# Kernel tuning notes

Hardware: AMD Instinct MI355X
Metric: run time of the kernel (lower is better)

Reference implementation:

```python
"""Two consecutive layers of a hybrid diffusion / flow-matching backbone over latent tokens.

Layer i uses token mixer (i mod 2): layer 0 = differential attention with 2-D axial rotary
positions, layer 1 = bidirectional RG-LRU recurrent block. Every layer is a macaron sandwich
(half-step SwiGLU FFN, token mixer, half-step SwiGLU FFN), each sub-layer adaLN-modulated from
SiLU(c) (latent tokens) or SiLU(c_ctx) (context tokens) and closed by DeepNorm post-LayerNorm
x <- LN(alpha*x + gate*sublayer(modulate(x))). Context tokens are an un-noised prefix sharing
all layer weights; they only read context, latent tokens read context + latent.

Inputs: x (BATCH, SEQ, D_MODEL), c (BATCH, D_MODEL), ctx (BATCH, CTX_LEN, D_MODEL), c_ctx (D_MODEL,),
plus per-layer weights (stacked along a leading layer axis). Output: (BATCH, SEQ, D_MODEL).
"""
import math
import jax
import jax.numpy as jnp
from jax import lax

D_MODEL = 2048
BATCH = 8
SEQ = 4096
DEPTH = 2

GRID_W = 64
CTX_LEN = 256
N_MIXERS = 2
N_ATTN_LAYERS = (DEPTH + N_MIXERS - 1) // N_MIXERS
N_LRU_LAYERS = DEPTH // N_MIXERS
N_SUBLAYERS = 3
DA_HEAD_DIM = 64
DA_HEADS = D_MODEL // (2 * DA_HEAD_DIM)
DA_V_DIM = 2 * DA_HEAD_DIM
Q_BLOCK = 128
ROPE_BASE = 10000.0
AXIS_ROT_DIM = DA_HEAD_DIM // 2
D_RNN = 2560
LRU_BLOCKS = 10
LRU_BLOCK_W = D_RNN // LRU_BLOCKS
CONV_W = 4
CONV_PAD_LEFT = 2
CONV_PAD_RIGHT = CONV_W - 1 - CONV_PAD_LEFT
LRU_C = 8.0
A_MIN = 0.9
A_MAX = 0.999
D_FF = 5632
FFN_RES_WEIGHT = 0.5
ALPHA = (2.0 * DEPTH) ** 0.25
BETA = (8.0 * DEPTH) ** -0.25
LN_EPS = 1e-6


def layer_norm(x, g, b):
    xf = x.astype(jnp.float32)
    mu = jnp.mean(xf, axis=-1, keepdims=True)
    var = jnp.mean(jnp.square(xf - mu), axis=-1, keepdims=True)
    y = (xf - mu) * lax.rsqrt(var + LN_EPS)
    return (y * g.astype(jnp.float32) + b.astype(jnp.float32)).astype(x.dtype)


def rms_norm(x, g):
    xf = x.astype(jnp.float32)
    y = xf * lax.rsqrt(jnp.mean(jnp.square(xf), axis=-1, keepdims=True) + LN_EPS)
    return (y * g.astype(jnp.float32)).astype(x.dtype)


def modulate(x, shift, scale):
    return x * (1 + scale) + shift


def split_mod(mod):
    return mod[..., 0, :, :], mod[..., 1, :, :], mod[..., 2, :, :]


def swiglu(u, w_gate, w_up, w_down):
    return (jax.nn.silu(u @ w_gate) * (u @ w_up)) @ w_down


def ffn_sublayer(x, mod, w_gate, w_up, w_down, g, b):
    shift, scale, gate = split_mod(mod)
    h = swiglu(modulate(x, shift, scale), w_gate, w_up, w_down)
    return layer_norm(ALPHA * x + FFN_RES_WEIGHT * gate * h, g, b)


def axial_rope_tables(n_tokens):
    rows = n_tokens // GRID_W
    row = jnp.repeat(jnp.arange(rows, dtype=jnp.float32), GRID_W)
    col = jnp.tile(jnp.arange(GRID_W, dtype=jnp.float32), rows)
    inv_freq = ROPE_BASE ** (-jnp.arange(0, AXIS_ROT_DIM, 2, dtype=jnp.float32) / AXIS_ROT_DIM)
    ang_r = row[:, None] * inv_freq[None, :]
    ang_c = col[:, None] * inv_freq[None, :]
    return jnp.cos(ang_r), jnp.sin(ang_r), jnp.cos(ang_c), jnp.sin(ang_c)


def _rope_1d(x, cos, sin):
    cos = cos[:, None, None, :].astype(x.dtype)
    sin = sin[:, None, None, :].astype(x.dtype)
    x1, x2 = jnp.split(x, 2, axis=-1)
    return jnp.concatenate([x1 * cos - x2 * sin, x1 * sin + x2 * cos], axis=-1)


def apply_axial_rope(x, tables):
    cos_r, sin_r, cos_c, sin_c = tables
    x_row, x_col = jnp.split(x, 2, axis=-1)
    return jnp.concatenate([_rope_1d(x_row, cos_r, sin_r), _rope_1d(x_col, cos_c, sin_c)], axis=-1)


def diff_attn_core(q, k, v, lam):
    s = jnp.einsum('bqhed,bkhed->bheqk', q * (DA_HEAD_DIM ** -0.5), k,
                   preferred_element_type=jnp.float32)
    p = jax.nn.softmax(s, axis=-1)
    a = p[:, :, 0] - lam * p[:, :, 1]
    return jnp.einsum('bhqk,bkhv->bqhv', a.astype(v.dtype), v)


def diff_attention(u, uc, w_qkv, w_o, lq1, lk1, lq2, lk2, subln_g, lambda_init, need_ctx):
    B, S, _ = u.shape
    f32 = jnp.float32
    lam = (jnp.exp(jnp.sum(lq1.astype(f32) * lk1.astype(f32)))
           - jnp.exp(jnp.sum(lq2.astype(f32) * lk2.astype(f32))) + lambda_init)

    def proj(t):
        n = t.shape[1]
        q, k, v = jnp.split(t @ w_qkv, 3, axis=-1)
        return (q.reshape(B, n, DA_HEADS, 2, DA_HEAD_DIM),
                k.reshape(B, n, DA_HEADS, 2, DA_HEAD_DIM),
                v.reshape(B, n, DA_HEADS, DA_V_DIM))

    def finish(o):
        o = rms_norm(o, subln_g) * (1.0 - lambda_init)
        return o.reshape(o.shape[0], o.shape[1], D_MODEL) @ w_o

    tables = axial_rope_tables(S)
    q, k, v = proj(u)
    q = apply_axial_rope(q, tables)
    k = apply_axial_rope(k, tables)
    qc, kc, vc = proj(uc)
    k_all = jnp.concatenate([kc, k], axis=1)
    v_all = jnp.concatenate([vc, v], axis=1)
    n_blk = S // Q_BLOCK
    q_blocks = jnp.moveaxis(q.reshape(B, n_blk, Q_BLOCK, DA_HEADS, 2, DA_HEAD_DIM), 1, 0)
    o = lax.map(lambda qb: diff_attn_core(qb, k_all, v_all, lam), q_blocks)
    o = jnp.moveaxis(o, 0, 1).reshape(B, S, DA_HEADS, DA_V_DIM)
    out = finish(o)
    out_c = finish(diff_attn_core(qc, kc, vc, lam)) if need_ctx else None
    return out, out_c


def depthwise_conv_centred(x, w, b):
    n = x.shape[1]
    xp = jnp.pad(x, ((0, 0), (CONV_PAD_LEFT, CONV_PAD_RIGHT), (0, 0)))
    y = xp[:, 0:n] * w[0]
    for j in range(1, CONV_W):
        y = y + xp[:, j:j + n] * w[j]
    return y + b


def block_diag_linear(x, w, b):
    xb = x.reshape(x.shape[0], x.shape[1], LRU_BLOCKS, LRU_BLOCK_W)
    y = jnp.einsum('bnhi,hij->bnhj', xb, w)
    return y.reshape(x.shape) + b


def rglru_coeffs(xr, w_a, b_a, w_i, b_i, a_param):
    f32 = jnp.float32
    r = jax.nn.sigmoid(block_diag_linear(xr, w_a, b_a)).astype(f32)
    i = jax.nn.sigmoid(block_diag_linear(xr, w_i, b_i)).astype(f32)
    log_a = -LRU_C * r * jax.nn.softplus(-a_param.astype(f32))
    a = jnp.exp(log_a)
    mult = jnp.sqrt(-jnp.expm1(2.0 * log_a))
    return a, mult * i * xr.astype(f32)


def _combine(left, right):
    a1, b1 = left
    a2, b2 = right
    return a1 * a2, a2 * b1 + b2


def linear_scan(a, b, h0, reverse):
    a_cum, b_cum = lax.associative_scan(_combine, (a, b), reverse=reverse, axis=1)
    if h0 is None:
        return b_cum
    return b_cum + a_cum * h0[:, None, :]


def rglru_mixer(u, uc, w_in, conv_w, conv_b, w_a, b_a, w_i, b_i, a_param, w_out, need_ctx):
    def branches(t):
        g, xr = jnp.split(t @ w_in, 2, axis=-1)
        return jax.nn.gelu(g), depthwise_conv_centred(xr, conv_w, conv_b)

    g, xr = branches(u)
    gc, xrc = branches(uc)
    h_lat = []
    h_ctx = []
    for d, rev in enumerate((False, True)):
        ac, bc = rglru_coeffs(xrc, w_a[d], b_a[d], w_i[d], b_i[d], a_param[d])
        hc = linear_scan(ac, bc, None, rev)
        h0 = hc[:, 0] if rev else hc[:, -1]
        a, b = rglru_coeffs(xr, w_a[d], b_a[d], w_i[d], b_i[d], a_param[d])
        h_lat.append(linear_scan(a, b, h0, rev))
        h_ctx.append(hc)
    out = ((h_lat[0] + h_lat[1]).astype(u.dtype) * g) @ w_out
    out_c = (((h_ctx[0] + h_ctx[1]).astype(uc.dtype) * gc) @ w_out) if need_ctx else None
    return out, out_c


def _normal(key, shape, scale):
    return jax.random.normal(key, shape, jnp.float32) * scale


def setup_inputs(seed: int = 0) -> dict:
    key = jax.random.key(seed)
    ks = jax.random.split(key, 28)
    D = D_MODEL
    a0 = jax.random.uniform(ks[25], (N_LRU_LAYERS, 2, D_RNN), jnp.float32, A_MIN, A_MAX)
    return {
        "x": _normal(ks[0], (BATCH, SEQ, D), 1.0),
        "c": _normal(ks[1], (BATCH, D), 1.0),
        "ctx": _normal(ks[2], (BATCH, CTX_LEN, D), 1.0),
        "c_ctx": _normal(ks[3], (D,), 1.0),
        "w_ada": _normal(ks[4], (DEPTH, D, N_SUBLAYERS * 3 * D), 0.5 * D ** -0.5),
        "b_ada": _normal(ks[5], (DEPTH, N_SUBLAYERS * 3 * D), 0.02),
        "ln_g": 1.0 + _normal(ks[6], (DEPTH, N_SUBLAYERS, D), 0.02),
        "ln_b": _normal(ks[7], (DEPTH, N_SUBLAYERS, D), 0.02),
        "ffn_w_gate": _normal(ks[8], (DEPTH, 2, D, D_FF), D ** -0.5),
        "ffn_w_up": _normal(ks[9], (DEPTH, 2, D, D_FF), D ** -0.5),
        "ffn_w_down": _normal(ks[10], (DEPTH, 2, D_FF, D), BETA * D_FF ** -0.5),
        "attn_w_qkv": _normal(ks[11], (N_ATTN_LAYERS, D, 3 * D), D ** -0.5),
        "attn_w_o": _normal(ks[12], (N_ATTN_LAYERS, D, D), BETA * D ** -0.5),
        "attn_lambda_q1": _normal(ks[13], (N_ATTN_LAYERS, DA_HEAD_DIM), 0.1),
        "attn_lambda_k1": _normal(ks[14], (N_ATTN_LAYERS, DA_HEAD_DIM), 0.1),
        "attn_lambda_q2": _normal(ks[15], (N_ATTN_LAYERS, DA_HEAD_DIM), 0.1),
        "attn_lambda_k2": _normal(ks[16], (N_ATTN_LAYERS, DA_HEAD_DIM), 0.1),
        "attn_subln_g": 1.0 + _normal(ks[17], (N_ATTN_LAYERS, DA_V_DIM), 0.02),
        "lru_w_in": _normal(ks[18], (N_LRU_LAYERS, D, 2 * D_RNN), D ** -0.5),
        "lru_conv_w": _normal(ks[19], (N_LRU_LAYERS, CONV_W, D_RNN), CONV_W ** -0.5),
        "lru_conv_b": _normal(ks[20], (N_LRU_LAYERS, D_RNN), 0.02),
        "lru_w_a": _normal(ks[21], (N_LRU_LAYERS, 2, LRU_BLOCKS, LRU_BLOCK_W, LRU_BLOCK_W), LRU_BLOCK_W ** -0.5),
        "lru_b_a": _normal(ks[22], (N_LRU_LAYERS, 2, D_RNN), 0.02),
        "lru_w_i": _normal(ks[23], (N_LRU_LAYERS, 2, LRU_BLOCKS, LRU_BLOCK_W, LRU_BLOCK_W), LRU_BLOCK_W ** -0.5),
        "lru_b_i": _normal(ks[24], (N_LRU_LAYERS, 2, D_RNN), 0.02),
        "lru_a_param": jnp.log(a0) - jnp.log1p(-a0),
        "lru_w_out": _normal(ks[26], (N_LRU_LAYERS, D_RNN, D), BETA * D_RNN ** -0.5),
    }


def reference(x, c, ctx, c_ctx, w_ada, b_ada, ln_g, ln_b, ffn_w_gate, ffn_w_up, ffn_w_down,
              attn_w_qkv, attn_w_o, attn_lambda_q1, attn_lambda_k1, attn_lambda_q2, attn_lambda_k2,
              attn_subln_g, lru_w_in, lru_conv_w, lru_conv_b, lru_w_a, lru_b_a, lru_w_i, lru_b_i,
              lru_a_param, lru_w_out):
    B, S, D = x.shape
    xc = ctx
    for i in range(DEPTH):
        need_ctx = i < DEPTH - 1
        m = (jax.nn.silu(c) @ w_ada[i] + b_ada[i]).reshape(B, N_SUBLAYERS, 3, 1, D)
        mc = (jax.nn.silu(c_ctx) @ w_ada[i] + b_ada[i]).reshape(N_SUBLAYERS, 3, 1, D)

        x = ffn_sublayer(x, m[:, 0], ffn_w_gate[i, 0], ffn_w_up[i, 0], ffn_w_down[i, 0], ln_g[i, 0], ln_b[i, 0])
        xc = ffn_sublayer(xc, mc[0], ffn_w_gate[i, 0], ffn_w_up[i, 0], ffn_w_down[i, 0], ln_g[i, 0], ln_b[i, 0])

        sh, sc, gt = split_mod(m[:, 1])
        shc, scc, gtc = split_mod(mc[1])
        u = modulate(x, sh, sc)
        uc = modulate(xc, shc, scc)
        j = i // N_MIXERS
        if i % N_MIXERS == 0:
            lambda_init = 0.8 - 0.6 * math.exp(-0.3 * i)
            o, oc = diff_attention(u, uc, attn_w_qkv[j], attn_w_o[j], attn_lambda_q1[j], attn_lambda_k1[j],
                                   attn_lambda_q2[j], attn_lambda_k2[j], attn_subln_g[j], lambda_init, need_ctx)
        else:
            o, oc = rglru_mixer(u, uc, lru_w_in[j], lru_conv_w[j], lru_conv_b[j], lru_w_a[j], lru_b_a[j],
                                lru_w_i[j], lru_b_i[j], lru_a_param[j], lru_w_out[j], need_ctx)
        x = layer_norm(ALPHA * x + gt * o, ln_g[i, 1], ln_b[i, 1])
        if need_ctx:
            xc = layer_norm(ALPHA * xc + gtc * oc, ln_g[i, 1], ln_b[i, 1])

        x = ffn_sublayer(x, m[:, 2], ffn_w_gate[i, 1], ffn_w_up[i, 1], ffn_w_down[i, 1], ln_g[i, 2], ln_b[i, 2])
        if need_ctx:
            xc = ffn_sublayer(xc, mc[2], ffn_w_gate[i, 1], ffn_w_up[i, 1], ffn_w_down[i, 1], ln_g[i, 2], ln_b[i, 2])
    return x
```

## Files before the change

kernel.hip:

```cpp
#include <hip/hip_runtime.h>
#include <cstdio>
#include <cstdint>

#define LAS __attribute__((address_space(3)))
#define GAS __attribute__((address_space(1)))
typedef unsigned short bf16_t;
typedef short bf16x8 __attribute__((ext_vector_type(8)));
typedef float f32x4 __attribute__((ext_vector_type(4)));
typedef float f32x2 __attribute__((ext_vector_type(2)));
typedef float f32x16 __attribute__((ext_vector_type(16)));
typedef unsigned u32x4 __attribute__((ext_vector_type(4)));
typedef unsigned u32x2 __attribute__((ext_vector_type(2)));
typedef GAS unsigned gu32;

constexpr int D = 2048, NB = 8, SEQ = 4096, CTXL = 256;
constexpr int TL = NB * SEQ;
constexpr int TC = NB * CTXL;
constexpr int T = TL + TC;
constexpr int HKT = 5632 / 64;
constexpr int WP2 = 2048 + 64, WP5 = 5632 + 128, WPR = 2560 + 64;
constexpr int FF = 5632, DR = 2560, NMOD = 9 * D;
constexpr float ALPHA = 1.4142135623730951f;
constexpr float LN_EPS = 1e-6f;
constexpr float LOG2E = 1.4426950408889634f;
constexpr float QSCALE = 0.125f * LOG2E;
constexpr int QROWS = 34 * 256;

constexpr size_t MiB = 1u << 20;
constexpr size_t WS_CTL = 0, CTL_ZERO_BYTES = 1 * MiB;
constexpr size_t WS_MOD = 1 * MiB;
constexpr size_t WS_TAB = 3 * MiB;
constexpr size_t WS_LAM = 3 * MiB + 16384;
constexpr size_t WS_C8 = 3 * MiB + 32768;
constexpr size_t WS_STATS = 3 * MiB + 131072;
constexpr size_t WS_WGU = 4 * MiB;
constexpr size_t SZ_WGU = (size_t)11264 * WP2 * 2, SZ_WD = (size_t)2048 * WP5 * 2;
constexpr size_t WS_WD = 186 * MiB;
constexpr size_t WS_WQK = 276 * MiB, WS_WV = 293 * MiB, WS_WO = 302 * MiB;
constexpr size_t WS_WIN = 311 * MiB, WS_WAI = 332 * MiB, WS_WOUT = 337 * MiB;
static_assert(WS_WGU + 4 * SZ_WGU <= WS_WD && WS_WD + 4 * SZ_WD <= WS_WQK && WS_WQK + (size_t)4096 * WP2 * 2 <= WS_WV && WS_WV + (size_t)2048 * WP2 * 2 <= WS_WO && WS_WO + (size_t)2048 * WP2 * 2 <= WS_WIN
              && WS_WIN + (size_t)5120 * WP2 * 2 <= WS_WAI && WS_WAI + (size_t)10240 * 256 * 2 <= WS_WOUT && WS_WOUT + (size_t)2048 * WPR * 2 <= 348 * MiB, "weight map");
constexpr size_t WS_X = 348 * MiB;
constexpr size_t WS_U = 620 * MiB;
constexpr size_t WS_H = 756 * MiB;
constexpr size_t WS_Q = 756 * MiB, WS_K = 892 * MiB, WS_VT = 1028 * MiB, WS_O = 620 * MiB;
constexpr size_t WS_GG = 620 * MiB, WS_XR = 790 * MiB, WS_XC = 960 * MiB, WS_ULRU = 960 * MiB, WS_AB = 790 * MiB;
constexpr size_t AB_ARR = (size_t)QROWS * DR * 2;
constexpr size_t WS_PH = 1130 * MiB;
constexpr size_t WS_CARRY = 1138 * MiB;
constexpr size_t WS_PART = 1146 * MiB;
constexpr size_t WS_END = 1210 * MiB;
static_assert(WS_H + (size_t)T * FF * 2 <= WS_PART && WS_XC + (size_t)T * DR * 2 <= WS_PH, "activation map");
static_assert(WS_AB + 4 * AB_ARR <= WS_XC, "AB fits in XR's region");

constexpr int CW_BAR = 4096;
constexpr int LDS_BYTES = 147456;
constexpr int MISC_OFF = 131072 + 320;

typedef __bf16 bf16x2_t __attribute__((ext_vector_type(2)));
__device__ __forceinline__ unsigned cvt_pk_bf16(float lo, float hi) { f32x2 v = {lo, hi}; bf16x2_t b = __builtin_convertvector(v, bf16x2_t); return __builtin_bit_cast(unsigned, b); }
__device__ __forceinline__ unsigned f2bf(float f) { unsigned u = __builtin_bit_cast(unsigned, f); return (u + 0x7fffu + ((u >> 16) & 1u)) >> 16; }
__device__ __forceinline__ unsigned pk2(float lo, float hi) { return f2bf(lo) | (f2bf(hi) << 16); }
__device__ __forceinline__ float bf_lo(unsigned w) { return __uint_as_float(w << 16); }
__device__ __forceinline__ float bf_hi(unsigned w) { return __uint_as_float(w & 0xffff0000u); }
typedef _Float16 h2_t __attribute__((ext_vector_type(2)));
__device__ __forceinline__ unsigned pk_f16(float a, float b) { h2_t v = {(_Float16)a, (_Float16)b}; return __builtin_bit_cast(unsigned, v); }
__device__ __forceinline__ float h_lo(unsigned w) { h2_t v = __builtin_bit_cast(h2_t, w); return (float)v.x; }
__device__ __forceinline__ float h_hi(unsigned w) { h2_t v = __builtin_bit_cast(h2_t, w); return (float)v.y; }
__device__ __forceinline__ float fast_sigmoid(float x) { return __builtin_amdgcn_rcpf(1.0f + __builtin_amdgcn_exp2f(-LOG2E * x)); }
__device__ __forceinline__ float wave_sum(float v) {
#pragma unroll
    for (int o = 1; o < 64; o <<= 1) v += __shfl_xor(v, o);
    return v;
}
__device__ __forceinline__ float swap32(float v) { return __shfl_xor(v, 32); }

#define XB_TMO      128
#define XB_XCNT(j)  (256  + 64 * (j))
#define XB_XSUB(j)  (1280 + 64 * (j))
#define XB_XGEN(j)  (2304 + 64 * (j))
#define XB_TOP      3328
#define XB_TOPGEN   3392
#define XCD_BAR_WORDS 3456
#define XB_SPIN_CAP (1u << 22)
__device__ __forceinline__ unsigned xb_ld(unsigned* p)              { return __hip_atomic_load(p, __ATOMIC_RELAXED, __HIP_MEMORY_SCOPE_AGENT); }
__device__ __forceinline__ unsigned xb_add(unsigned* p, unsigned v) { return __hip_atomic_fetch_add(p, v, __ATOMIC_RELAXED, __HIP_MEMORY_SCOPE_AGENT); }
__device__ __forceinline__ unsigned xb_xcc_id() { return (unsigned)__builtin_amdgcn_s_getreg((3 << 11) | 20) & 0xFu; }
#define XB_SPIN(cond, bar) do { unsigned _sp = 0; while (cond) { __builtin_amdgcn_s_sleep(1); \
    if ((++_sp & 255u) == 0u) { if (xb_ld(&(bar)[XB_TMO])) break; if (_sp > XB_SPIN_CAP) { atomicAdd(&(bar)[XB_TMO], 1u); break; } } } } while (0)
struct XcdBarrier { unsigned* bar; unsigned x; volatile LAS unsigned* st; };
__device__ __forceinline__ XcdBarrier xcd_barrier_post(unsigned* bar, volatile LAS unsigned* st) {
    XcdBarrier b; b.bar = bar; b.x = xb_xcc_id(); b.st = st;
    if (threadIdx.x == 0) (void)xb_add(&bar[XB_XCNT(b.x)], 1u);
    return b;
}
__device__ __forceinline__ void xcd_barrier_complete(unsigned* bar, unsigned x, unsigned& nloc, unsigned& nx) {
    const unsigned G = gridDim.x * gridDim.y * gridDim.z;
    unsigned sum, cnt, mine, sp = 0u;
    for (;;) {
        sum = 0u; cnt = 0u; mine = 0u;
#pragma unroll
        for (unsigned j = 0; j < 16; ++j) { const unsigned c = xb_ld(&bar[XB_XCNT(j)]); sum += c; cnt += (c > 0u) ? 1u : 0u; mine = (j == x) ? c : mine; }
        if (sum == G) break;
        __builtin_amdgcn_s_sleep(1);
        if ((++sp & 255u) == 0u) { if (xb_ld(&bar[XB_TMO])) break; if (sp > XB_SPIN_CAP) { atomicAdd(&bar[XB_TMO], 1u); break; } }
    }
    nloc = mine > 0u ? mine : 1u; nx = cnt > 0u ? cnt : 1u;
}
__device__ __forceinline__ void xcd_barrier(const XcdBarrier& b) {
    asm volatile("s_waitcnt vmcnt(0)" ::: "memory");
    __syncthreads();
    if (threadIdx.x == 0) {
        unsigned* bar = b.bar;
        __builtin_amdgcn_s_waitcnt(0);
        unsigned nloc = b.st[0], nx = b.st[1];
        if (nloc == 0u) { xcd_barrier_complete(bar, b.x, nloc, nx); b.st[0] = nloc; b.st[1] = nx; }
        const unsigned old = xb_add(&bar[XB_XSUB(b.x)], 1u);
        const unsigned gen = old / nloc;
        if (old + 1u == (gen + 1u) * nloc) {
            __builtin_amdgcn_fence(__ATOMIC_RELEASE, "agent");
            asm volatile("s_waitcnt vmcnt(0)" ::: "memory");
            const unsigned og = xb_add(&bar[XB_TOP], 1u);
            const unsigned tg = og / nx;
            if (og + 1u == (tg + 1u) * nx) xb_add(&bar[XB_TOPGEN], 1u);
            else XB_SPIN(xb_ld(&bar[XB_TOPGEN]) == tg, bar);
            __builtin_amdgcn_fence(__ATOMIC_ACQUIRE, "agent");
            xb_add(&bar[XB_XGEN(b.x)], 1u);
            asm volatile("s_waitcnt vmcnt(0)" ::: "memory");
        } else {
            XB_SPIN(xb_ld(&bar[XB_XGEN(b.x)]) == gen, bar);
            __builtin_amdgcn_fence(__ATOMIC_ACQUIRE, "agent");
            asm volatile("s_waitcnt vmcnt(0)" ::: "memory");
        }
    }
    __syncthreads();
}

namespace pg8 {
constexpr int BM = 256, BK = 64, HALF = 128, HTB = HALF * BK * 2, STAGE_BYTES = 8 * HTB, NXCD = 8, WGM = 4;
__host__ __device__ __forceinline__ int lds_byte(int r, int c) { const int st = (r >> 4) * 2 + (c >> 5), rr = r & 15, cc = c & 31, ob = rr * 64 + cc * 2; return st * 1024 + (ob ^ (((ob >> 9) & 1) << 5)); }
__host__ __device__ __forceinline__ void stage_rc(int b, int& R, int& C) { const int st = b / 1024, sb = b % 1024, swz = sb ^ (((sb >> 9) & 1) << 5); R = (st >> 1) * 16 + swz / 64; C = (st & 1) * 32 + (swz % 64) / 2; }
__host__ __device__ __forceinline__ int perm32(int rho) { const int n = rho >> 4, i = rho & 15; return 8 * (i >> 2) + 4 * n + (i & 3); }

struct Unit { int pm, pn; size_t aoff, boff; int kt, part; };
struct Gemm { const bf16_t* A; const bf16_t* Bt; int lda, ldb, K; size_t kstepA = 128, kstepB = 128; };

__device__ __forceinline__ bool order_next(int nM, int nN, int G, int c, int i, int& pm, int& pn) {
    const int nwg = nM * nN; const long L = (long)i * G + c; if (L >= nwg) return false;
    int wgid = (int)L; { const int q = nwg / NXCD, r = nwg % NXCD, xcd = wgid % NXCD, off = wgid / NXCD; wgid = (xcd < r ? xcd * (q + 1) : r * (q + 1) + (xcd - r) * q) + off; }
    const int nig = WGM * nN, gid = wgid / nig, fm = gid * WGM, gsz = (nM - fm) < WGM ? (nM - fm) : WGM;
    pm = fm + ((wgid % nig) % gsz); pn = (wgid % nig) / gsz; return true;
}
struct StdOrder {
    int nM, nN, G, c, kt; size_t astep, bstep;
    __device__ __forceinline__ void init(int M, int N, int lda, int ldb, int K, int G_, int c_) { nM = M / BM; nN = N / BM; G = G_; c = c_; kt = K / BK; astep = (size_t)BM * lda * 2; bstep = (size_t)BM * ldb * 2; }
    __device__ __forceinline__ bool next(int i, Unit& u) const { if (!order_next(nM, nN, G, c, i, u.pm, u.pn)) return false; u.aoff = (size_t)u.pm * astep; u.boff = (size_t)u.pn * bstep; u.kt = kt; u.part = -1; return true; }
};
struct SplitOrder {
    int G, c, K; size_t astep, bstep, kqA, kqB;
    __device__ __forceinline__ void init(int lda, int ldb, int K_, int G_, int c_) { G = G_; c = c_; K = K_; astep = (size_t)BM * lda * 2; bstep = (size_t)BM * ldb * 2; kqA = (size_t)(K_ / 4) * 2; kqB = kqA; }
    __device__ __forceinline__ bool next(int i, Unit& u) const {
        if (order_next(128, 8, G, c, i, u.pm, u.pn)) { u.aoff = (size_t)u.pm * astep; u.boff = (size_t)u.pn * bstep; u.kt = K / BK; u.part = -1; return true; }
        const long s = (long)i * G + c - 1024; if (s < 0 || s >= 256) return false;
        const int cu = (int)s >> 2, ks = (int)s & 3, kq = K / 4;
        u.pm = 128 + (cu >> 3); u.pn = cu & 7; u.aoff = (size_t)u.pm * astep + (size_t)ks * kqA; u.boff = (size_t)u.pn * bstep + (size_t)ks * kqB; u.kt = kq / BK; u.part = ks; return true;
    }
};
struct GateOrder {
    int G, c, q;
    __device__ __forceinline__ bool next(int i, Unit& u) const {
        if (!order_next(34, 40, G, c, i, u.pm, u.pn)) return false;
        const int gp = u.pm < 32 ? 32 * q + u.pm : 128 + 2 * q + (u.pm - 32);
        const int blk = (u.pn % 20) >> 1;
        u.aoff = ((size_t)gp * BM * DR + (size_t)blk * 256) * 2; u.boff = (size_t)u.pn * BM * 256 * 2; u.kt = 4; u.part = -1; return true;
    }
};

template <class Epi, class Sched, bool ALIGN_EPI>
__device__ __forceinline__ void gemm_phase(LAS unsigned char* lds, const Gemm g, const Sched& S, const Epi& E) {
    int tid = threadIdx.x; asm volatile("" : "+v"(tid));
    const int wid = __builtin_amdgcn_readfirstlane(tid >> 6), lane = tid & 63, wr = wid >> 2, wc = wid & 3, fr = lane & 15, fq = lane >> 4;
    unsigned voffA[2], voffB[2];
#pragma unroll
    for (int i = 0; i < 2; ++i) { int R, C; stage_rc(tid * 16 + i * 8192, R, C); const int Rb = Epi::PERM ? ((R & ~31) + perm32(R & 31)) : R;
        voffA[i] = (unsigned)(R * g.lda + C) * 2u; voffB[i] = (unsigned)(Rb * g.ldb + C) * 2u; }
    const size_t kstep = g.kstepB, kstepA = g.kstepA;
    const size_t hstepA = (size_t)HALF * g.lda * 2, hstepB = (size_t)HALF * g.ldb * 2;
    const unsigned ldsw = (unsigned)wid * 1024u;
    const int aoff = lds_byte(wr * 64 + fr, fq * 8), boff = lds_byte(wc * 32 + fr, fq * 8);
#define PG8_SA(b, h) (((b) * 2 + (h)) * HTB)
#define PG8_SB(b, h) ((4 + (b) * 2 + (h)) * HTB)
#define PG8_STAGE(bufoff, gbase, voff) do { _Pragma("unroll") for (int _i = 0; _i < 2; ++_i) \
        __builtin_amdgcn_global_load_lds((const unsigned*)((const char*)(gbase) + (voff)[_i]), (LAS unsigned*)(lds + (bufoff) + ldsw + _i * 8192), 16, 0, 0); } while (0)
#define PG8_LDA(dst, b, h) do { _Pragma("unroll") for (int m = 0; m < 4; ++m) _Pragma("unroll") for (int k = 0; k < 2; ++k) dst[m][k] = *(const LAS bf16x8*)(lds + PG8_SA(b, h) + aoff + m * 2048 + k * 1024); } while (0)
#define PG8_LDB(dst, b, h) do { _Pragma("unroll") for (int n = 0; n < 2; ++n) _Pragma("unroll") for (int k = 0; k < 2; ++k) dst[n][k] = *(const LAS bf16x8*)(lds + PG8_SB(b, h) + boff + n * 2048 + k * 1024); } while (0)
#define PG8_MMA(ai, bj, At, Bt) do { __builtin_amdgcn_s_setprio(1); _Pragma("unroll") for (int m = 0; m < 4; ++m) _Pragma("unroll") for (int n = 0; n < 2; ++n) _Pragma("unroll") for (int k = 0; k < 2; ++k) \
        acc[ai][bj][m][n] = __builtin_amdgcn_mfma_f32_16x16x32_bf16(Bt[n][k], At[m][k], acc[ai][bj][m][n], 0, 0, 0); __builtin_amdgcn_s_setprio(0); } while (0)
#define PG8_WAIT_V(n) asm volatile("s_waitcnt vmcnt(" #n ")" ::: "memory")
#define PG8_WAIT_L(n) asm volatile("s_waitcnt lgkmcnt(" #n ")" ::: "memory")
#define PG8_BAR __builtin_amdgcn_s_barrier()
#define PG8_SCHED __builtin_amdgcn_sched_barrier(0)
    Unit cur, nxt; int ui = 0;
    if (!S.next(0, cur)) return;
    f32x4 acc[2][2][4][2];
#pragma unroll
    for (int a = 0; a < 2; ++a)
#pragma unroll
        for (int b = 0; b < 2; ++b)
#pragma unroll
            for (int m = 0; m < 4; ++m)
#pragma unroll
                for (int n = 0; n < 2; ++n) acc[a][b][m][n] = (f32x4){0.f, 0.f, 0.f, 0.f};
    bf16x8 At[4][2], B0[2][2], B1[2][2];
    const char* cA = (const char*)g.A + cur.aoff; const char* cB = (const char*)g.Bt + cur.boff;
    PG8_STAGE(PG8_SB(0, 0), cB, voffB); PG8_STAGE(PG8_SB(0, 1), cB + hstepB, voffB); PG8_STAGE(PG8_SA(0, 0), cA, voffA); PG8_STAGE(PG8_SA(0, 1), cA + hstepA, voffA);
    if (wr == 1) PG8_BAR;
    PG8_WAIT_V(2); PG8_BAR;
    PG8_STAGE(PG8_SB(1, 0), cB + kstep, voffB); PG8_STAGE(PG8_SA(1, 0), cA + kstepA, voffA); PG8_STAGE(PG8_SB(1, 1), cB + hstepB + kstep, voffB);
    PG8_WAIT_V(6); PG8_BAR;
    for (;;) {
        const bool has_next = S.next(ui + 1, nxt);
        const char* nA = has_next ? (const char*)g.A + nxt.aoff : cA; const char* nB = has_next ? (const char*)g.Bt + nxt.boff : cB;
        const int nt = cur.kt;
#pragma unroll 1
        for (int t = 0; t < nt; t += 2) {
            const bool last = (t == nt - 2);
            const char* a1 = cA + (size_t)(t + 1) * kstepA;
            const char* a2 = last ? nA : cA + (size_t)(t + 2) * kstepA; const char* b2 = last ? nB : cB + (size_t)(t + 2) * kstep;
            const char* a3 = a2 + kstepA; const char* b3 = b2 + kstep;
            PG8_LDB(B0, 0, 0); PG8_LDB(B1, 0, 1); PG8_SCHED; PG8_LDA(At, 0, 0); PG8_STAGE(PG8_SA(1, 1), a1 + hstepA, voffA);
            PG8_WAIT_V(8); PG8_WAIT_L(0); PG8_BAR; PG8_MMA(0, 0, At, B0); PG8_MMA(0, 1, At, B1); PG8_BAR; PG8_SCHED;
            PG8_LDA(At, 0, 1); PG8_STAGE(PG8_SB(0, 0), b2, voffB); PG8_STAGE(PG8_SB(0, 1), b2 + hstepB, voffB); PG8_STAGE(PG8_SA(0, 0), a2, voffA);
            PG8_WAIT_V(8); PG8_WAIT_L(0); PG8_BAR; PG8_MMA(1, 0, At, B0); PG8_MMA(1, 1, At, B1); PG8_BAR; PG8_SCHED;
            PG8_LDB(B0, 1, 0); PG8_LDB(B1, 1, 1); PG8_SCHED; PG8_LDA(At, 1, 0); PG8_STAGE(PG8_SA(0, 1), a2 + hstepA, voffA);
            PG8_WAIT_V(8); PG8_WAIT_L(0); PG8_BAR; PG8_MMA(0, 0, At, B0); PG8_MMA(0, 1, At, B1); PG8_BAR; PG8_SCHED;
            PG8_LDA(At, 1, 1); PG8_STAGE(PG8_SB(1, 0), b3, voffB); PG8_STAGE(PG8_SB(1, 1), b3 + hstepB, voffB); PG8_STAGE(PG8_SA(1, 0), a3, voffA);
            PG8_WAIT_V(8); PG8_WAIT_L(0); PG8_BAR; PG8_MMA(1, 0, At, B0); PG8_MMA(1, 1, At, B1); PG8_BAR; PG8_SCHED;
        }
        if constexpr (ALIGN_EPI) { if (wr == 0) PG8_BAR; }
        E(acc, cur, wr, wc, fr, fq);
        if (!has_next) break;
#pragma unroll
        for (int a = 0; a < 2; ++a)
#pragma unroll
            for (int b = 0; b < 2; ++b)
#pragma unroll
                for (int m = 0; m < 4; ++m)
#pragma unroll
                    for (int n = 0; n < 2; ++n) acc[a][b][m][n] = (f32x4){0.f, 0.f, 0.f, 0.f};
        cur = nxt; cA = nA; cB = nB; ++ui;
        if constexpr (ALIGN_EPI) { if (wr == 1) PG8_BAR; }
    }
    PG8_WAIT_V(0);
    if constexpr (!ALIGN_EPI) { if (wr == 0) PG8_BAR; }
    PG8_BAR;
#undef PG8_SA
#undef PG8_SB
#undef PG8_STAGE
#undef PG8_LDA
#undef PG8_LDB
#undef PG8_MMA
#undef PG8_WAIT_V
#undef PG8_WAIT_L
#undef PG8_BAR
#undef PG8_SCHED
}

typedef f32x4 Acc[2][2][4][2];

struct EpiSwiGLU {
    static constexpr bool PERM = true;
    bf16_t* H;
    __device__ __forceinline__ void operator()(const Acc& acc, const Unit& u, int wr, int wc, int fr, int fq) const {
        bf16_t* hp = H + (((size_t)u.pm * HKT + 2 * u.pn + (wc >> 1)) * 256 + wr * 64 + fr) * 64 + (wc & 1) * 32 + 8 * fq;
#pragma unroll
        for (int ai = 0; ai < 2; ++ai)
#pragma unroll
            for (int m = 0; m < 4; ++m) {
                const f32x4 g0 = acc[ai][0][m][0], g1 = acc[ai][0][m][1], u0 = acc[ai][1][m][0], u1 = acc[ai][1][m][1];
                float h[8];
#pragma unroll
                for (int j = 0; j < 4; ++j) { h[j] = g0[j] * fast_sigmoid(g0[j]) * u0[j]; h[4 + j] = g1[j] * fast_sigmoid(g1[j]) * u1[j]; }
                u32x4 w; w.x = cvt_pk_bf16(h[0], h[1]); w.y = cvt_pk_bf16(h[2], h[3]); w.z = cvt_pk_bf16(h[4], h[5]); w.w = cvt_pk_bf16(h[6], h[7]);
                *(u32x4*)(hp + (size_t)(ai * HALF + m * 16) * 64) = w;
            }
    }
};
template <bool LNIN> struct EpiResid {
    static constexpr bool PERM = false;
    const float* res_lat; const float* res_ctx; float* X; const float* gate_tab; float gscale;
    const float* stats; const float* lng; const float* lnb;
    float* part;
    __device__ __forceinline__ void operator()(const Acc& acc, const Unit& u, int wr, int wc, int fr, int fq) const {
        if (u.part >= 0) {
            float* pb = part + ((size_t)u.part * TC + (size_t)(u.pm - 128) * BM + wr * 64 + fr) * D + u.pn * BM + wc * 32 + 4 * fq;
#pragma unroll
            for (int ai = 0; ai < 2; ++ai)
#pragma unroll
                for (int m = 0; m < 4; ++m)
#pragma unroll
                    for (int bj = 0; bj < 2; ++bj)
#pragma unroll
                        for (int n = 0; n < 2; ++n) *(f32x4*)(pb + (size_t)(ai * HALF + m * 16) * D + bj * HALF + n * 16) = acc[ai][bj][m][n];
            return;
        }
        const int bidx = u.pm < 128 ? (u.pm >> 4) : 8;
        const int r0 = wr * 64 + fr, col0 = u.pn * BM + wc * 32 + 4 * fq;
        const float* gate = gate_tab + (size_t)bidx * NMOD + col0;
        const float* rbase = (u.pm < 128 ? res_lat + (size_t)u.pm * BM * D : res_ctx + (size_t)(u.pm - 128) * BM * D) + (size_t)r0 * D + col0;
        float* xbase = X + ((size_t)u.pm * BM + r0) * D + col0;
        const float* stp = stats + ((size_t)u.pm * BM + r0) * 2;
#pragma unroll
        for (int bj = 0; bj < 2; ++bj)
#pragma unroll
            for (int n = 0; n < 2; ++n) {
                const int co = bj * HALF + n * 16;
                const f32x4 gv = *(const f32x4*)(gate + co) * gscale;
                f32x4 ga = (f32x4){ALPHA, ALPHA, ALPHA, ALPHA}, ba = (f32x4){0.f, 0.f, 0.f, 0.f};
                if constexpr (LNIN) { ga = *(const f32x4*)(lng + col0 + co) * ALPHA; ba = *(const f32x4*)(lnb + col0 + co) * ALPHA; }
#pragma unroll
                for (int ai = 0; ai < 2; ++ai)
#pragma unroll
                    for (int m = 0; m < 4; ++m) { const int rr = ai * HALF + m * 16; const size_t ro = (size_t)rr * D + co;
                        f32x4 r = *(const f32x4*)(rbase + ro);
                        if constexpr (LNIN) { const f32x2 st = *(const f32x2*)(stp + rr * 2); r = (r - st.x) * st.y; }
                        *(f32x4*)(xbase + ro) = r * ga + ba + gv * acc[ai][bj][m][n]; }
                asm volatile("" ::: "memory"); }
    }
};
struct EpiQK {
    static constexpr bool PERM = true;
    bf16_t* Q; bf16_t* Kb; const float* tab;
    __device__ __forceinline__ void operator()(const Acc& acc, const Unit& u, int wr, int wc, int fr, int fq) const {
        const bool is_q = u.pn < 8, lat = u.pm < 128;
        bf16_t* dst = is_q ? Q : Kb;
        const int col0 = (u.pn & 7) * BM + wc * 32 + 8 * fq, row0 = u.pm * BM + wr * 64 + fr;
        const float sc = is_q ? QSCALE : 1.0f;
        const int ax = wc & 1;
#pragma unroll
        for (int ai = 0; ai < 2; ++ai) {
            const int prow = (4 * u.pm + 2 * ai + wr) & 63;
#pragma unroll
            for (int m = 0; m < 4; ++m) {
                const int pos = ax ? (16 * m + fr) : prow;
                f32x4 t0 = (f32x4){1.f, 0.f, 1.f, 0.f}, t1 = t0;
                if (lat) { const float* tp = tab + (size_t)(pos * 16 + 4 * fq) * 2; t0 = *(const f32x4*)tp; t1 = *(const f32x4*)(tp + 4); }
#pragma unroll
                for (int bj = 0; bj < 2; ++bj) {
                    const f32x4 v0 = acc[ai][bj][m][0], v1 = acc[ai][bj][m][1];
                    float o[8];
                    o[0] = v0[0] * t0[0] - v0[1] * t0[1]; o[1] = v0[0] * t0[1] + v0[1] * t0[0];
                    o[2] = v0[2] * t0[2] - v0[3] * t0[3]; o[3] = v0[2] * t0[3] + v0[3] * t0[2];
                    o[4] = v1[0] * t1[0] - v1[1] * t1[1]; o[5] = v1[0] * t1[1] + v1[1] * t1[0];
                    o[6] = v1[2] * t1[2] - v1[3] * t1[3]; o[7] = v1[2] * t1[3] + v1[3] * t1[2];
                    u32x4 w; w.x = cvt_pk_bf16(o[0] * sc, o[1] * sc); w.y = cvt_pk_bf16(o[2] * sc, o[3] * sc); w.z = cvt_pk_bf16(o[4] * sc, o[5] * sc); w.w = cvt_pk_bf16(o[6] * sc, o[7] * sc);
                    *(u32x4*)(dst + (size_t)(row0 + ai * HALF + m * 16) * D + col0 + bj * HALF) = w;
                }
            }
        }
    }
};
struct EpiBf16 {
    static constexpr bool PERM = true;
    bf16_t* O; int ldc;
    __device__ __forceinline__ void operator()(const Acc& acc, const Unit& u, int wr, int wc, int fr, int fq) const {
        const int row0 = u.pm * BM + wr * 64 + fr, col0 = u.pn * BM + wc * 32 + 8 * fq;
#pragma unroll
        for (int ai = 0; ai < 2; ++ai)
#pragma unroll
            for (int m = 0; m < 4; ++m) { bf16_t* rowp = O + (size_t)(row0 + ai * HALF + m * 16) * ldc + col0;
#pragma unroll
                for (int bj = 0; bj < 2; ++bj) { const f32x4 v0 = acc[ai][bj][m][0], v1 = acc[ai][bj][m][1];
                    u32x4 w; w.x = cvt_pk_bf16(v0[0], v0[1]); w.y = cvt_pk_bf16(v0[2], v0[3]); w.z = cvt_pk_bf16(v1[0], v1[1]); w.w = cvt_pk_bf16(v1[2], v1[3]);
                    *(u32x4*)(rowp + bj * HALF) = w; } }
    }
};
struct EpiWin {
    static constexpr bool PERM = true;
    bf16_t* GG; bf16_t* XR;
    __device__ __forceinline__ void operator()(const Acc& acc, const Unit& u, int wr, int wc, int fr, int fq) const {
        const bool isg = u.pn < 10;
        bf16_t* dst = isg ? GG : XR;
        const int row0 = u.pm * BM + wr * 64 + fr, col0 = (isg ? u.pn : u.pn - 10) * BM + wc * 32 + 8 * fq;
#pragma unroll
        for (int ai = 0; ai < 2; ++ai)
#pragma unroll
            for (int m = 0; m < 4; ++m) { bf16_t* rowp = dst + (size_t)(row0 + ai * HALF + m * 16) * DR + col0;
#pragma unroll
                for (int bj = 0; bj < 2; ++bj) { f32x4 v0 = acc[ai][bj][m][0], v1 = acc[ai][bj][m][1];
                    if (isg) {
#pragma unroll
                        for (int j = 0; j < 4; ++j) { const float x = v0[j], y = v1[j];
                            v0[j] = x * fast_sigmoid(1.5957691216057308f * (x + 0.044715f * x * x * x));
                            v1[j] = y * fast_sigmoid(1.5957691216057308f * (y + 0.044715f * y * y * y)); } }
                    u32x4 w; w.x = cvt_pk_bf16(v0[0], v0[1]); w.y = cvt_pk_bf16(v0[2], v0[3]); w.z = cvt_pk_bf16(v1[0], v1[1]); w.w = cvt_pk_bf16(v1[2], v1[3]);
                    *(u32x4*)(rowp + bj * HALF) = w; } }
    }
};
struct EpiGates {
    static constexpr bool PERM = true;
    const bf16_t* XC; const float* ba; const float* bi; const float* c8; unsigned short* AB; int q;
    __device__ __forceinline__ void operator()(const Acc& acc, const Unit& u, int wr, int wc, int fr, int fq) const {
        const int d = u.pn / 20, blk = (u.pn % 20) >> 1, half = u.pn & 1;
        const int ch0 = blk * 256 + half * 128 + wc * 32 + 8 * fq;
        const int gp = u.pm < 32 ? 32 * q + u.pm : 128 + 2 * q + (u.pm - 32);
        const int r0 = wr * 64 + fr;
        const bf16_t* xcp = XC + ((size_t)gp * BM + r0) * DR + ch0;
        unsigned short* A1 = AB + (size_t)(2 * d) * ((size_t)QROWS * DR) + ((size_t)u.pm * BM + r0) * DR + ch0;
        unsigned short* Bq = A1 + (size_t)QROWS * DR;
#pragma unroll
        for (int n = 0; n < 2; ++n) {
            const f32x4 bav = *(const f32x4*)(ba + d * DR + ch0 + 4 * n), biv = *(const f32x4*)(bi + d * DR + ch0 + 4 * n), cv = *(const f32x4*)(c8 + d * DR + ch0 + 4 * n);
#pragma unroll
            for (int ai = 0; ai < 2; ++ai)
#pragma unroll
                for (int m = 0; m < 4; ++m) {
                    const size_t ro = (size_t)(ai * HALF + m * 16) * DR + 4 * n;
                    const u32x2 xw = *(const u32x2*)(xcp + ro);
                    const float xc[4] = {bf_lo(xw.x), bf_hi(xw.x), bf_lo(xw.y), bf_hi(xw.y)};
                    f32x4 ga = acc[ai][0][m][n], gi = acc[ai][1][m][n];
                    asm volatile("" : "+v"(ga), "+v"(gi));
                    float am[4], bb[4];
#pragma unroll
                    for (int j = 0; j < 4; ++j) {
                        const float r = fast_sigmoid(ga[j] + bav[j]), ig = fast_sigmoid(gi[j] + biv[j]);
                        const float a = __builtin_amdgcn_exp2f(r * cv[j] * LOG2E);
                        const float a1 = 1.0f - a;
                        am[j] = a1; bb[j] = __builtin_sqrtf(a1 * (1.0f + a)) * ig * xc[j];
                    }
                    u32x2 wa, wb;
                    wa.x = pk_f16(am[0], am[1]); wa.y = pk_f16(am[2], am[3]); wb.x = pk_f16(bb[0], bb[1]); wb.y = pk_f16(bb[2], bb[3]);
                    *(u32x2*)(A1 + ro) = wa; *(u32x2*)(Bq + ro) = wb;
                    asm volatile("" ::: "memory");
                }
        }
    }
};
}

struct Params {
    const float* in[27];
    float* out;
    unsigned char* ws;
};

#define KAS __attribute__((address_space(4)))
__device__ __forceinline__ const float* ldparam(int k) { const KAS char* kp = (const KAS char*)__builtin_amdgcn_kernarg_segment_ptr(); asm volatile("" : "+s"(kp)); return *(const float* const KAS*)(kp + 8 * k); }
#define PIN(k) ldparam(k)
#define POUT() ((float*)ldparam(27))

struct Ctx {
    LAS unsigned char* lds;
    unsigned char* ws;
    int tid, lane, wave, vcu, G;
};

__device__ __forceinline__ int opaque_tid() { int t = threadIdx.x; asm volatile("" : "+v"(t)); return t; }
__device__ __forceinline__ Ctx fresh(const Ctx& C0) { Ctx R = C0; const int t = opaque_tid(); R.tid = t; R.lane = t & 63; R.wave = __builtin_amdgcn_readfirstlane(t >> 6); return R; }

template <bool QKPERM, int TKT = 0>
__device__ __forceinline__ void transpose_item(const float* W, int ldw, int k0, int n0, bf16_t* WT, int ldo, int orow0, LAS float* scr, int lane) {
    f32x4 ld[8];
#pragma unroll
    for (int i = 0; i < 8; ++i) ld[i] = *(const f32x4*)(W + (size_t)(k0 + 8 * i + (lane >> 3)) * ldw + n0 + 4 * (lane & 7));
#pragma unroll
    for (int i = 0; i < 8; ++i) { LAS float* d = scr + (8 * i + (lane >> 3)) * 33 + 4 * (lane & 7); d[0] = ld[i][0]; d[1] = ld[i][1]; d[2] = ld[i][2]; d[3] = ld[i][3]; }
    asm volatile("s_waitcnt lgkmcnt(0)" ::: "memory");
    const int c = lane & 7;
#pragma unroll
    for (int j = 0; j < 4; ++j) { const int n = (lane >> 3) + 8 * j; const LAS float* s = scr + (8 * c) * 33 + n;
        u32x4 o; o.x = pk2(s[0 * 33], s[1 * 33]); o.y = pk2(s[2 * 33], s[3 * 33]); o.z = pk2(s[4 * 33], s[5 * 33]); o.w = pk2(s[6 * 33], s[7 * 33]);
        const int np = QKPERM ? (2 * (n & 15) + (n >> 4)) : n;
        if constexpr (TKT > 0) { const int orow = orow0 + np; *(u32x4*)(WT + ((size_t)((orow >> 8) * TKT + (k0 >> 6)) * 256 + (orow & 255)) * 64 + 8 * c) = o; }
        else *(u32x4*)(WT + (size_t)(orow0 + np) * ldo + k0 + 8 * c) = o; }
    asm volatile("s_waitcnt lgkmcnt(0)" ::: "memory");
}

namespace wc {
constexpr int I_G = 32 * 176, I_D = 88 * 64, I_QK = 32 * 128, I_V = 32 * 64, I_O = 32 * 64, I_IN = 32 * 160, I_A = 20 * 32, I_OUT = 40 * 64;
constexpr int GU0 = 0, WD0 = 8 * I_G, ATT0 = WD0 + 4 * I_D, LRU0 = ATT0 + I_QK + I_V + I_O, NITEMS = LRU0 + I_IN + 2 * I_A + I_OUT;
}
__device__ __forceinline__ void convert_weights(const Ctx& C0, const Params& P, int lo, int hi, int widx, int wcount) {
    const Ctx C = fresh(C0);
    using namespace wc;
    LAS float* scr = (LAS float*)(C.lds + C.wave * 16384);
    bf16_t* Wgu = (bf16_t*)(C.ws + WS_WGU); bf16_t* Wd = (bf16_t*)(C.ws + WS_WD);
    for (int it = lo + widx; it < hi; it += wcount) {
        int r = it;
        if (r < 8 * I_G) {
            const int lf = r / (2 * I_G); r -= lf * 2 * I_G; const int which = r / I_G; r -= which * I_G;
            const int kb = r / 176, nb = r % 176, n0 = nb * 32;
            const float* W = (which ? PIN(9) : PIN(8)) + (size_t)lf * D * FF;
            transpose_item<false, 32>(W, FF, kb * 64, n0, Wgu + (size_t)lf * 11264 * WP2, WP2, 256 * (n0 >> 7) + (n0 & 127) + which * 128, scr, C.lane);
            continue; }
        r -= 8 * I_G;
        if (r < 4 * I_D) { const int lf = r / I_D; r -= lf * I_D; const int kb = r / 64, nb = r % 64;
            transpose_item<false, 88>(PIN(10) + (size_t)lf * FF * D, D, kb * 64, nb * 32, Wd + (size_t)lf * D * WP5, WP5, nb * 32, scr, C.lane); continue; }
        r -= 4 * I_D;
        if (r < I_QK) { const int kb = r / 128, nb = r % 128;
            transpose_item<true>(PIN(11), 3 * D, kb * 64, nb * 32, (bf16_t*)(C.ws + WS_WQK), WP2, nb * 32, scr, C.lane); continue; }
        r -= I_QK;
        if (r < I_V) { const int kb = r / 64, nb = r % 64;
            transpose_item<false>(PIN(11), 3 * D, kb * 64, 2 * D + nb * 32, (bf16_t*)(C.ws + WS_WV), WP2, nb * 32, scr, C.lane); continue; }
        r -= I_V;
        if (r < I_O) { const int kb = r / 64, nb = r % 64;
            transpose_item<false>(PIN(12), D, kb * 64, nb * 32, (bf16_t*)(C.ws + WS_WO), WP2, nb * 32, scr, C.lane); continue; }
        r -= I_O;
        if (r < I_IN) { const int kb = r / 160, nb = r % 160;
            transpose_item<false>(PIN(18), 2 * DR, kb * 64, nb * 32, (bf16_t*)(C.ws + WS_WIN), WP2, nb * 32, scr, C.lane); continue; }
        r -= I_IN;
        if (r < 2 * I_A) { const int which = r / I_A; r -= which * I_A; const int mat = r / 32; r -= mat * 32; const int kb = r / 8, nb = r % 8, n0 = nb * 32;
            const float* W = (which ? PIN(23) : PIN(21)) + (size_t)mat * 256 * 256;
            transpose_item<false>(W, 256, kb * 64, n0, (bf16_t*)(C.ws + WS_WAI), 256, (mat * 2 + (n0 >> 7)) * 256 + (n0 & 127) + which * 128, scr, C.lane); continue; }
        r -= 2 * I_A;
        { const int kb = r / 64, nb = r % 64;
            transpose_item<false>(PIN(26), D, kb * 64, nb * 32, (bf16_t*)(C.ws + WS_WOUT), WPR, nb * 32, scr, C.lane); }
    }
}

__device__ __forceinline__ void convert_in_tail(const Ctx& C, const Params& P, int nunits, int lo, int hi) {
    const int rem = nunits % C.G, cid = (int)blockIdx.x;
    if (rem == 0) convert_weights(C, P, lo, hi, cid * 8 + C.wave, C.G * 8);
    else if (cid >= rem) convert_weights(C, P, lo, hi, (cid - rem) * 8 + C.wave, (C.G - rem) * 8);
}

__device__ __forceinline__ void prologue_mod(const Ctx& C0, const Params& P, int layer, int wgi, int wgn) {
    const Ctx C = fresh(C0);
    LAS float* sc = (LAS float*)C.lds;
    LAS float* red = (LAS float*)(C.lds + 9 * 2048 * 4);
    for (int idx = C.tid; idx < 9 * D; idx += 512) { const int bidx = idx >> 11, k = idx & 2047; const float cv = bidx < 8 ? PIN(1)[bidx * D + k] : PIN(3)[k]; sc[idx] = cv / (1.0f + __expf(-cv)); }
    __syncthreads();
    float* MOD = (float*)(C.ws + WS_MOD);
    for (int item = wgi; item < 144; item += wgn) {
        const int n0 = item * 128;
        const float* W = PIN(4) + (size_t)layer * D * NMOD + n0 + 2 * C.lane;
        float a0[9], a1[9];
#pragma unroll
        for (int b = 0; b < 9; ++b) { a0[b] = 0.f; a1[b] = 0.f; }
        const int kbeg = C.wave * 256;
#pragma unroll 8
        for (int k = kbeg; k < kbeg + 256; ++k) {
            const f32x2 w = *(const f32x2*)(W + (size_t)k * NMOD);
#pragma unroll
            for (int b = 0; b < 9; ++b) { const float s = sc[b * 2048 + k]; a0[b] += s * w.x; a1[b] += s * w.y; }
        }
#pragma unroll
        for (int b = 0; b < 9; ++b) { red[(C.wave * 9 + b) * 128 + 2 * C.lane] = a0[b]; red[(C.wave * 9 + b) * 128 + 2 * C.lane + 1] = a1[b]; }
        __syncthreads();
        for (int idx = C.tid; idx < 9 * 128; idx += 512) { const int b = idx >> 7, col = idx & 127; float s = 0.f;
#pragma unroll
            for (int w = 0; w < 8; ++w) s += red[(w * 9 + b) * 128 + col];
            MOD[((size_t)layer * 9 + b) * NMOD + n0 + col] = s + PIN(5)[layer * NMOD + n0 + col]; }
        __syncthreads();
    }
}

__device__ __forceinline__ void prologue_small(const Ctx& C0, const Params& P) {
    const Ctx C = fresh(C0);
    if (C.vcu == 0) {
        float* tab = (float*)(C.ws + WS_TAB);
        for (int idx = C.tid; idx < 64 * 16; idx += 512) { const int pos = idx >> 4, j = idx & 15;
            const float inv = powf(10000.0f, -(float)(2 * j) / 32.0f); const float ang = (float)pos * inv;
            tab[2 * idx] = cosf(ang); tab[2 * idx + 1] = sinf(ang); }
        if (C.tid == 0) { float s1 = 0.f, s2 = 0.f; for (int i = 0; i < 64; ++i) { s1 += PIN(13)[i] * PIN(14)[i]; s2 += PIN(15)[i] * PIN(16)[i]; }
            *(float*)(C.ws + WS_LAM) = expf(s1) - expf(s2) + 0.2f; }
    }
    if (C.vcu == 1) {
        float* c8 = (float*)(C.ws + WS_C8);
        for (int idx = C.tid; idx < 2 * DR; idx += 512) { const float ap = PIN(25)[idx]; c8[idx] = -8.0f * log1pf(expf(-ap)); }
    }
}

__device__ __forceinline__ void prep_phase(const Ctx& C0, const Params& P) {
    const Ctx C = fresh(C0);
    const float* MOD = (const float*)(C.ws + WS_MOD);
    bf16_t* U = (bf16_t*)(C.ws + WS_U);
    const int gw = C.vcu * 8 + C.wave, NGW = C.G * 8;
    for (int row = gw; row < T; row += NGW) {
        const int bidx = row < TL ? (row >> 12) : 8;
        const float* xr = (row < TL ? PIN(0) + (size_t)row * D : PIN(2) + (size_t)(row - TL) * D) + 4 * C.lane;
        const float* sh = MOD + (size_t)bidx * NMOD + 4 * C.lane; const float* scl = sh + D;
#pragma unroll
        for (int j = 0; j < 8; ++j) { const f32x4 v = *(const f32x4*)(xr + 256 * j), s = *(const f32x4*)(sh + 256 * j), c = *(const f32x4*)(scl + 256 * j);
            const f32x4 o = v * (c + 1.0f) + s; u32x2 w; w.x = cvt_pk_bf16(o[0], o[1]); w.y = cvt_pk_bf16(o[2], o[3]);
            *(u32x2*)(U + (size_t)row * D + 256 * j + 4 * C.lane) = w; }
    }
}

struct CtxComb { const float* part; const float* res_raw; const float* pg; const float* pb; const float* gate; float gscale; bool on; };
__device__ __forceinline__ void ln_phase(const Ctx& C0, int M, const float* lng, const float* lnb, const float* modn  , bf16_t* U, float* out, const CtxComb cc) {
    const Ctx C = fresh(C0);
    float* X = (float*)(C.ws + WS_X);
    f32x2* ST = (f32x2*)(C.ws + WS_STATS);
    const int gw = C.vcu * 8 + C.wave, NGW = C.G * 8;
    f32x4 g[8], b[8];
#pragma unroll
    for (int j = 0; j < 8; ++j) { g[j] = *(const f32x4*)(lng + 256 * j + 4 * C.lane); b[j] = *(const f32x4*)(lnb + 256 * j + 4 * C.lane); }
    for (int row = gw; row < M; row += NGW) {
        float* xr = X + (size_t)row * D + 4 * C.lane;
        f32x4 v[8]; float s = 0.f;
        if (cc.on && row >= TL) {
            const size_t co = (size_t)(row - TL) * D + 4 * C.lane;
            f32x2 ost = (f32x2){0.f, 1.f}; if (!cc.res_raw) ost = ST[row];
#pragma unroll
            for (int j = 0; j < 8; ++j) { const float* pp = cc.part + co + 256 * j;
                const f32x4 sum = (*(const f32x4*)pp + *(const f32x4*)(pp + (size_t)TC * D)) + (*(const f32x4*)(pp + (size_t)2 * TC * D) + *(const f32x4*)(pp + (size_t)3 * TC * D));
                f32x4 r;
                if (cc.res_raw) r = *(const f32x4*)(cc.res_raw + co + 256 * j);
                else r = (*(const f32x4*)(xr + 256 * j) - ost.x) * ost.y * *(const f32x4*)(cc.pg + 256 * j + 4 * C.lane) + *(const f32x4*)(cc.pb + 256 * j + 4 * C.lane);
                v[j] = r * ALPHA + *(const f32x4*)(cc.gate + 256 * j + 4 * C.lane) * cc.gscale * sum;
                *(f32x4*)(xr + 256 * j) = v[j]; }
        } else {
#pragma unroll
            for (int j = 0; j < 8; ++j) v[j] = *(const f32x4*)(xr + 256 * j);
        }
#pragma unroll
        for (int j = 0; j < 8; ++j) s += (v[j][0] + v[j][1]) + (v[j][2] + v[j][3]);
        const float mean = wave_sum(s) * (1.0f / D); float s2 = 0.f;
#pragma unroll
        for (int j = 0; j < 8; ++j) { v[j] = v[j] - mean; s2 += (v[j][0] * v[j][0] + v[j][1] * v[j][1]) + (v[j][2] * v[j][2] + v[j][3] * v[j][3]); }
        const float rstd = 1.0f / sqrtf(wave_sum(s2) * (1.0f / D) + LN_EPS);
        if (C.lane == 0) ST[row] = (f32x2){mean, rstd};
#pragma unroll
        for (int j = 0; j < 8; ++j) v[j] = v[j] * rstd * g[j] + b[j];
        if (out) {
#pragma unroll
            for (int j = 0; j < 8; ++j) *(f32x4*)(out + (size_t)row * D + 256 * j + 4 * C.lane) = v[j];
        }
        if (modn) {
            const int bidx = row < TL ? (row >> 12) : 8;
            const float* sh = modn + (size_t)bidx * NMOD + 4 * C.lane; const float* scl = sh + D;
#pragma unroll
            for (int j = 0; j < 8; ++j) { const f32x4 s4 = *(const f32x4*)(sh + 256 * j), c4 = *(const f32x4*)(scl + 256 * j);
                const f32x4 o = v[j] * (c4 + 1.0f) + s4; u32x2 w; w.x = cvt_pk_bf16(o[0], o[1]); w.y = cvt_pk_bf16(o[2], o[3]);
                *(u32x2*)(U + (size_t)row * D + 256 * j + 4 * C.lane) = w; }
        }
    }
}

namespace att {
constexpr int SLOT = 16384, LDS_K = 0, LDS_V = 4 * SLOT;
#define ATT_SBAR() __builtin_amdgcn_sched_barrier(0)
__device__ __forceinline__ float rowmax32(const f32x16& a, const f32x16& b) {
    float x = __builtin_fmaxf(__builtin_fmaxf(a[0], a[1]), b[0]), y = __builtin_fmaxf(__builtin_fmaxf(a[2], a[3]), b[1]);
    x = __builtin_fmaxf(__builtin_fmaxf(x, b[2]), b[3]);
#pragma unroll
    for (int r = 4; r < 16; r += 4) { x = __builtin_fmaxf(__builtin_fmaxf(x, a[r]), a[r + 1]); y = __builtin_fmaxf(__builtin_fmaxf(y, a[r + 2]), a[r + 3]); x = __builtin_fmaxf(__builtin_fmaxf(x, b[r]), b[r + 1]); y = __builtin_fmaxf(__builtin_fmaxf(y, b[r + 2]), b[r + 3]); }
    float m = __builtin_fmaxf(x, y);
    auto rr = __builtin_amdgcn_permlane32_swap(__float_as_uint(m), __float_as_uint(m), false, false);
    return __builtin_fmaxf(__uint_as_float(rr[0]), __uint_as_float(rr[1]));
}
__device__ __forceinline__ float halfsum(float x) { auto rr = __builtin_amdgcn_permlane32_swap(__float_as_uint(x), __float_as_uint(x), false, false); return __uint_as_float(rr[0]) + __uint_as_float(rr[1]); }
__device__ __forceinline__ void unit(const Ctx& C, const bf16_t* Q, const bf16_t* Kb, const bf16_t* VT, bf16_t* O, int qrow0, int h, int NT, int krow_ctx, int krow_lat, const float* lamp, const float* subg) {
    int lane = (int)(threadIdx.x & 63u); asm volatile("" : "+v"(lane));
    const int wid = __builtin_amdgcn_readfirstlane((int)(threadIdx.x >> 6)), l32 = lane & 31, hi = lane >> 5, qsub = wid >> 1, e = wid & 1;
    LAS unsigned char* lds = C.lds;
    unsigned koffl[2], voffl[2];
#pragma unroll
    for (int j = 0; j < 2; ++j) { const int p = 2 * wid + j;
        { const int r = 4 * p + (lane >> 4), c = (lane & 15) ^ (r & 15); koffl[j] = (unsigned)(r * D + h * 128 + c * 8) * 2u; }
        { const int v = 8 * p + (lane >> 3), c = (lane & 7) ^ ((v >> 1) & 7); voffl[j] = (unsigned)((h * 128 + v) * T + c * 8) * 2u; } }
#define ATT_KROW(t) ((t) < 4 ? krow_ctx + 64 * (t) : krow_lat + 64 * ((t) - 4))
#define ATT_DMA_K(t, slot) do { const char* b_ = (const char*)Kb + (size_t)ATT_KROW(t) * (D * 2); const int d_ = LDS_K + (slot) * SLOT + wid * 2048; \
        __builtin_amdgcn_global_load_lds((const unsigned*)(b_ + koffl[0]), (LAS unsigned*)(lds + d_), 16, 0, 0); \
        __builtin_amdgcn_global_load_lds((const unsigned*)(b_ + koffl[1]), (LAS unsigned*)(lds + d_ + 1024), 16, 0, 0); } while (0)
#define ATT_DMA_V(t, slotoff) do { const char* b_ = (const char*)VT + (size_t)ATT_KROW(t) * 2; const int d_ = LDS_V + (slotoff) + wid * 2048; \
        __builtin_amdgcn_global_load_lds((const unsigned*)(b_ + voffl[0]), (LAS unsigned*)(lds + d_), 16, 0, 0); \
        __builtin_amdgcn_global_load_lds((const unsigned*)(b_ + voffl[1]), (LAS unsigned*)(lds + d_ + 1024), 16, 0, 0); } while (0)
#define ATT_WAIT_BAR(N) do { asm volatile("" ::: "memory"); __builtin_amdgcn_s_waitcnt(0x0070 | (N)); asm volatile("s_barrier" ::: "memory"); } while (0)
    bf16x8 qf[4];
    { const bf16_t* qp = Q + (size_t)(qrow0 + 32 * qsub + l32) * D + h * 128 + e * 64 + 8 * hi;
#pragma unroll
      for (int ds = 0; ds < 4; ++ds) qf[ds] = *(const bf16x8*)(qp + 16 * ds); }
    ATT_DMA_K(0, 0); ATT_DMA_K(1, 1); ATT_DMA_K(2, 2); ATT_DMA_V(0, 0); ATT_DMA_K(3, 3); ATT_DMA_V(1, SLOT);
    const int pil = (l32 & ~12) | ((l32 & 4) << 1) | ((l32 & 8) >> 1);
    int kofs[4], vofs[4];
#pragma unroll
    for (int ds = 0; ds < 4; ++ds) kofs[ds] = LDS_K + pil * 256 + (((e * 8 + ds * 2 + hi) ^ (pil & 15)) << 4);
#pragma unroll
    for (int ks = 0; ks < 4; ++ks) vofs[ks] = LDS_V + l32 * 128 + (((2 * ks + hi) ^ ((l32 >> 1) & 7)) << 4);
#define ATT_KLD(dst, slot) do { _Pragma("unroll") for (int ds_ = 0; ds_ < 4; ++ds_) { dst[2 * ds_] = *(const LAS bf16x8*)(lds + (slot) * SLOT + kofs[ds_]); dst[2 * ds_ + 1] = *(const LAS bf16x8*)(lds + (slot) * SLOT + kofs[ds_] + 8192); } } while (0)
    f32x16 o[4];
#pragma unroll
    for (int vt = 0; vt < 4; ++vt)
#pragma unroll
        for (int r = 0; r < 16; ++r) o[vt][r] = 0.f;
    f32x16 negm;
    float mrow = 0.f, lsum = 0.f;
    bf16x8 kf[8];
    u32x4 pwA[4], pwB[4];
    f32x16 c0, c1;
    ATT_WAIT_BAR(8);
    ATT_KLD(kf, 0);
#pragma unroll
    for (int ds = 0; ds < 4; ++ds) { const f32x16 z16 = {0.f, 0.f, 0.f, 0.f, 0.f, 0.f, 0.f, 0.f, 0.f, 0.f, 0.f, 0.f, 0.f, 0.f, 0.f, 0.f};
        c0 = __builtin_amdgcn_mfma_f32_32x32x16_bf16(kf[2 * ds], qf[ds], ds == 0 ? z16 : c0, 0, 0, 0); c1 = __builtin_amdgcn_mfma_f32_32x32x16_bf16(kf[2 * ds + 1], qf[ds], ds == 0 ? z16 : c1, 0, 0, 0); }
    ATT_KLD(kf, 1);
    { const float rm = rowmax32(c0, c1); mrow = rm;
#pragma unroll
      for (int r = 0; r < 16; ++r) negm[r] = -mrow;
      asm volatile("" : "+v"(negm));
      float ps = 0.f;
#pragma unroll
      for (int r = 0; r < 16; ++r) { c0[r] = __builtin_amdgcn_exp2f(c0[r] - rm); c1[r] = __builtin_amdgcn_exp2f(c1[r] - rm); ps += c0[r] + c1[r]; }
      lsum = ps;
      pwA[0] = (u32x4){cvt_pk_bf16(c0[0], c0[1]), cvt_pk_bf16(c0[2], c0[3]), cvt_pk_bf16(c0[4], c0[5]), cvt_pk_bf16(c0[6], c0[7])};
      pwA[1] = (u32x4){cvt_pk_bf16(c0[8], c0[9]), cvt_pk_bf16(c0[10], c0[11]), cvt_pk_bf16(c0[12], c0[13]), cvt_pk_bf16(c0[14], c0[15])};
      pwA[2] = (u32x4){cvt_pk_bf16(c1[0], c1[1]), cvt_pk_bf16(c1[2], c1[3]), cvt_pk_bf16(c1[4], c1[5]), cvt_pk_bf16(c1[6], c1[7])};
      pwA[3] = (u32x4){cvt_pk_bf16(c1[8], c1[9]), cvt_pk_bf16(c1[10], c1[11]), cvt_pk_bf16(c1[12], c1[13]), cvt_pk_bf16(c1[14], c1[15])}; }
    int vs_prev = 0, vs_cur = SLOT, vs_next = 2 * SLOT;
#define ATT_ROT() do { const int t_ = vs_prev; vs_prev = vs_cur; vs_cur = vs_next; vs_next = t_; } while (0)
#define ATT_PEL(i) ((i) < 16 ? c0[(i) & 15] : c1[(i) & 15])
#define ATT_GAPB(g, VT_, VF, PWC, PWN, CV) do { o[VT_] = __builtin_amdgcn_mfma_f32_32x32x16_bf16(VF, __builtin_bit_cast(bf16x8, PWC[(g) >> 2]), o[VT_], 0, 0, 0); \
        { const float a_ = __builtin_amdgcn_exp2f(CV[(2 * (g)) & 15]), b_ = __builtin_amdgcn_exp2f(CV[(2 * (g) + 1) & 15]); \
          CV[(2 * (g)) & 15] = a_; CV[(2 * (g) + 1) & 15] = b_; lacc += a_; lacc += b_; PWN[(g) >> 2][(g) & 3] = cvt_pk_bf16(a_, b_); } ATT_SBAR(); } while (0)
#define ATT_VLD(dst, ks_) do { _Pragma("unroll") for (int vt_ = 0; vt_ < 4; ++vt_) dst[vt_] = *(const LAS bf16x8*)(vp_ + vofs[ks_] + vt_ * 4096); } while (0)
#define ATT_KLDH(dst, slot, h_) do { _Pragma("unroll") for (int ds_ = 2 * (h_); ds_ < 2 * (h_) + 2; ++ds_) { dst[2 * ds_] = *(const LAS bf16x8*)(lds + (slot) * SLOT + kofs[ds_]); dst[2 * ds_ + 1] = *(const LAS bf16x8*)(lds + (slot) * SLOT + kofs[ds_] + 8192); } } while (0)
#define ATT_STEP(PWC, PWN, T_, KREAD) do { \
        ATT_WAIT_BAR(4); \
        const LAS unsigned char* vp_ = lds + vs_prev; \
        bf16x8 vf0[4], vf1[4]; \
        ATT_VLD(vf0, 0); \
        ATT_SBAR(); \
        _Pragma("unroll") for (int ds_ = 0; ds_ < 4; ++ds_) { c0 = __builtin_amdgcn_mfma_f32_32x32x16_bf16(kf[2 * ds_], qf[ds_], ds_ == 0 ? negm : c0, 0, 0, 0); c1 = __builtin_amdgcn_mfma_f32_32x32x16_bf16(kf[2 * ds_ + 1], qf[ds_], ds_ == 0 ? negm : c1, 0, 0, 0); } \
        ATT_SBAR(); \
        { const int tk_ = (T_) + 3 < NT ? (T_) + 3 : NT - 1, tv_ = (T_) + 1 < NT ? (T_) + 1 : NT - 1; ATT_DMA_K(tk_, ((T_) + 3) & 3); ATT_DMA_V(tv_, vs_next); }     \
        ATT_SBAR(); \
        float fresc = 1.0f; bool resc = false; \
        { const float rm_ = rowmax32(c0, c1); \
          if (__builtin_expect(__any(rm_ > 8.0f), 0)) { const float dl_ = __builtin_fmaxf(rm_, 0.f); mrow += dl_; \
              _Pragma("unroll") for (int r_ = 0; r_ < 16; ++r_) { c0[r_] -= dl_; c1[r_] -= dl_; } \
              _Pragma("unroll") for (int r_ = 0; r_ < 16; ++r_) negm[r_] = -mrow; \
              asm volatile("" : "+v"(negm)); \
              fresc = __builtin_amdgcn_exp2f(-dl_); lsum *= fresc; resc = true; } } \
        ATT_SBAR(); \
        float lacc = 0.f; \
          \
        ATT_GAPB(0, 0, vf0[0], PWC, PWN, c0); ATT_VLD(vf1, 1); ATT_SBAR(); ATT_GAPB(1, 1, vf0[1], PWC, PWN, c0); ATT_GAPB(2, 2, vf0[2], PWC, PWN, c0); ATT_GAPB(3, 3, vf0[3], PWC, PWN, c0); \
        ATT_GAPB(4, 0, vf1[0], PWC, PWN, c0); ATT_VLD(vf0, 2); ATT_SBAR(); ATT_GAPB(5, 1, vf1[1], PWC, PWN, c0); ATT_GAPB(6, 2, vf1[2], PWC, PWN, c0); ATT_GAPB(7, 3, vf1[3], PWC, PWN, c0); \
        ATT_GAPB(8, 0, vf0[0], PWC, PWN, c1); ATT_VLD(vf1, 3); if (KREAD) { ATT_KLDH(kf, ((T_) + 1) & 3, 0); } ATT_SBAR(); ATT_GAPB(9, 1, vf0[1], PWC, PWN, c1); ATT_GAPB(10, 2, vf0[2], PWC, PWN, c1); ATT_GAPB(11, 3, vf0[3], PWC, PWN, c1); \
        ATT_GAPB(12, 0, vf1[0], PWC, PWN, c1); if (KREAD) { ATT_KLDH(kf, ((T_) + 1) & 3, 1); } ATT_SBAR(); ATT_GAPB(13, 1, vf1[1], PWC, PWN, c1); ATT_GAPB(14, 2, vf1[2], PWC, PWN, c1); ATT_GAPB(15, 3, vf1[3], PWC, PWN, c1); \
        lsum += lacc; \
        if (resc) { _Pragma("unroll") for (int vt_ = 0; vt_ < 4; ++vt_) _Pragma("unroll") for (int r_ = 0; r_ < 16; ++r_) o[vt_][r_] *= fresc; } \
        ATT_ROT(); \
    } while (0)
    int t = 1;
    for (; t + 2 < NT; t += 2) { ATT_STEP(pwA, pwB, t, true); ATT_STEP(pwB, pwA, t + 1, true); }
    ATT_STEP(pwA, pwB, t, false);
    ATT_WAIT_BAR(4);
    { const LAS unsigned char* vp_ = lds + vs_prev;
#pragma unroll
      for (int vt = 0; vt < 4; ++vt)
#pragma unroll
          for (int ks = 0; ks < 4; ++ks) { const bf16x8 vf = *(const LAS bf16x8*)(vp_ + vofs[ks] + vt * 4096);
              o[vt] = __builtin_amdgcn_mfma_f32_32x32x16_bf16(vf, __builtin_bit_cast(bf16x8, pwB[ks]), o[vt], 0, 0, 0); } }
    ATT_WAIT_BAR(0);
    const float ltot = halfsum(lsum);
    const float inv = 1.0f / ltot;
    LAS float* ex = (LAS float*)(lds + qsub * 16384);
    if (e == 1) {
        const float f = inv * *lamp;
#pragma unroll
        for (int vt = 0; vt < 4; ++vt)
#pragma unroll
            for (int r = 0; r < 16; ++r) { const int v = 32 * vt + (r & 3) + 8 * (r >> 2) + 4 * hi; ex[v * 32 + l32] = o[vt][r] * f; }
    }
    __syncthreads();
    if (e == 0) {
        float ss = 0.f;
#pragma unroll
        for (int vt = 0; vt < 4; ++vt)
#pragma unroll
            for (int r = 0; r < 16; ++r) { const int v = 32 * vt + (r & 3) + 8 * (r >> 2) + 4 * hi; const float d = o[vt][r] * inv - ex[v * 32 + l32]; o[vt][r] = d; ss += d * d; }
        ss = halfsum(ss);
        const float rs = 0.8f / sqrtf(ss * (1.0f / 128.0f) + LN_EPS);
        asm volatile("s_waitcnt lgkmcnt(0)" ::: "memory");
        LAS unsigned char* st = (LAS unsigned char*)ex;
        const float* sgp = subg; asm volatile("" : "+s"(sgp));
#pragma unroll
        for (int vt = 0; vt < 4; ++vt)
#pragma unroll
            for (int rg = 0; rg < 4; ++rg) { const int v = 32 * vt + 8 * rg + 4 * hi; const f32x4 gg = *(const f32x4*)(sgp + v);
                u32x2 w; w.x = cvt_pk_bf16(o[vt][4 * rg] * rs * gg[0], o[vt][4 * rg + 1] * rs * gg[1]); w.y = cvt_pk_bf16(o[vt][4 * rg + 2] * rs * gg[2], o[vt][4 * rg + 3] * rs * gg[3]);
                *(LAS u32x2*)(st + l32 * 272 + v * 2) = w; }
        asm volatile("s_waitcnt lgkmcnt(0)" ::: "memory");
#pragma unroll
        for (int i = 0; i < 8; ++i) { const int c = lane + 64 * i, row = c >> 4, cg = c & 15;
            const u32x4 v = *(const LAS u32x4*)(st + row * 272 + cg * 16);
            *(u32x4*)(O + (size_t)(qrow0 + 32 * qsub + row) * D + h * 128 + cg * 8) = v; }
    }
    asm volatile("s_waitcnt vmcnt(0)" ::: "memory");
    __syncthreads();
#undef ATT_KROW
#undef ATT_DMA_K
#undef ATT_DMA_V
#undef ATT_WAIT_BAR
#undef ATT_KLD
#undef ATT_ROT
#undef ATT_PEL
#undef ATT_GAPB
#undef ATT_VLD
#undef ATT_KLDH
#undef ATT_STEP
}
}

__device__ __forceinline__ void attn_phase(const Ctx& C, const float* subg) {
    const bf16_t* Q = (const bf16_t*)(C.ws + WS_Q); const bf16_t* Kb = (const bf16_t*)(C.ws + WS_K); const bf16_t* VT = (const bf16_t*)(C.ws + WS_VT);
    bf16_t* O = (bf16_t*)(C.ws + WS_O);
    const float* lamp = (const float*)(C.ws + WS_LAM);
    const int bx = blockIdx.x, G = C.G;
    for (int i = 0; i * G + bx < 4096; ++i) {
        const int uidx = i * G + bx;
        const int bh = (G == 256) ? (bx & 7) + 8 * i : (uidx >> 5), qb = (G == 256) ? (bx >> 3) : (uidx & 31);
        const int b = bh >> 4, h = bh & 15;
        att::unit(C, Q, Kb, VT, O, b * SEQ + qb * 128, h, 68, TL + b * CTXL, b * SEQ, lamp, subg);
    }
    for (int uidx = bx; uidx < 256; uidx += G) { const int bh = uidx >> 1, b = bh >> 4, h = bh & 15;
        att::unit(C, Q, Kb, VT, O, TL + b * CTXL + (uidx & 1) * 128, h, 4, TL + b * CTXL, 0, lamp, subg); }
}

__device__ __forceinline__ void conv_phase(const Ctx& C0, const float* cw, const float* cb) {
    const Ctx C = fresh(C0);
    const bf16_t* XR = (const bf16_t*)(C.ws + WS_XR); bf16_t* XC = (bf16_t*)(C.ws + WS_XC);
    const int gw = C.vcu * 8 + C.wave, NGW = C.G * 8;
    constexpr int NRB = T / 32;
    for (int item = gw; item < NRB * 5; item += NGW) {
        const int rb = item / 5, cg = item % 5, ch = cg * 512 + 8 * C.lane, r0 = rb * 32;
        const int seglen = r0 < TL ? SEQ : CTXL; const int sbase = r0 < TL ? (r0 & ~(SEQ - 1)) : TL + ((r0 - TL) & ~(CTXL - 1));
        const int s0 = r0 - sbase;
        float w[4][8], bias[8];
#pragma unroll
        for (int j = 0; j < 4; ++j) { const f32x4 a = *(const f32x4*)(cw + j * DR + ch), b = *(const f32x4*)(cw + j * DR + ch + 4);
#pragma unroll
            for (int k = 0; k < 4; ++k) { w[j][k] = a[k]; w[j][4 + k] = b[k]; } }
        { const f32x4 a = *(const f32x4*)(cb + ch), b = *(const f32x4*)(cb + ch + 4);
#pragma unroll
          for (int k = 0; k < 4; ++k) { bias[k] = a[k]; bias[4 + k] = b[k]; } }
        float win[4][8];
#define CV_LOAD(dst, s) do { const int s_ = (s); u32x4 x_ = (u32x4){0u, 0u, 0u, 0u}; if (s_ >= 0 && s_ < seglen) x_ = *(const u32x4*)(XR + (size_t)(sbase + s_) * DR + ch); \
        dst[0] = bf_lo(x_.x); dst[1] = bf_hi(x_.x); dst[2] = bf_lo(x_.y); dst[3] = bf_hi(x_.y); dst[4] = bf_lo(x_.z); dst[5] = bf_hi(x_.z); dst[6] = bf_lo(x_.w); dst[7] = bf_hi(x_.w); } while (0)
        CV_LOAD(win[0], s0 - 2); CV_LOAD(win[1], s0 - 1); CV_LOAD(win[2], s0);
        for (int i = 0; i < 32; ++i) {
            CV_LOAD(win[3], s0 + i + 1);
            float o[8];
#pragma unroll
            for (int k = 0; k < 8; ++k) o[k] = bias[k] + w[0][k] * win[0][k] + w[1][k] * win[1][k] + w[2][k] * win[2][k] + w[3][k] * win[3][k];
            u32x4 ow; ow.x = cvt_pk_bf16(o[0], o[1]); ow.y = cvt_pk_bf16(o[2], o[3]); ow.z = cvt_pk_bf16(o[4], o[5]); ow.w = cvt_pk_bf16(o[6], o[7]);
            *(u32x4*)(XC + (size_t)(r0 + i) * DR + ch) = ow;
#pragma unroll
            for (int k = 0; k < 8; ++k) { win[0][k] = win[1][k]; win[1][k] = win[2][k]; win[2][k] = win[3][k]; }
        }
#undef CV_LOAD
    }
}

__device__ __forceinline__ int chunk_row(int bb, int c) { return c < 4 ? 8192 + bb * 256 + 64 * c : bb * 4096 + 64 * (c - 4); }

__device__ __forceinline__ void scan_pass1(const Ctx& C0) {
    const Ctx C = fresh(C0);
    const unsigned short* AB = (const unsigned short*)(C.ws + WS_AB);
    f32x2* PH = (f32x2*)(C.ws + WS_PH);
    const int gw = C.vcu * 8 + C.wave, NGW = C.G * 8;
    for (int item = gw; item < 2 * 68 * 20; item += NGW) {
        const int bb = item / (68 * 20), rem = item % (68 * 20), c = rem / 20, ch = (rem % 20) * 128 + 2 * C.lane;
        const int r0 = chunk_row(bb, c);
#pragma unroll
        for (int dir = 0; dir < 2; ++dir) {
            const unsigned short* A1 = AB + (size_t)(2 * dir) * ((size_t)QROWS * DR) + ch;
            const unsigned short* Bq = AB + (size_t)(2 * dir + 1) * ((size_t)QROWS * DR) + ch;
            float P0 = 1.f, P1 = 1.f, H0 = 0.f, H1 = 0.f;
#pragma unroll 16
            for (int t = 0; t < 64; ++t) { const int r = r0 + (dir ? 63 - t : t);
                const unsigned aw = *(const unsigned*)(A1 + (size_t)r * DR), bw = *(const unsigned*)(Bq + (size_t)r * DR);
                const float a0 = 1.0f - h_lo(aw), a1 = 1.0f - h_hi(aw);
                H0 = a0 * H0 + h_lo(bw); H1 = a1 * H1 + h_hi(bw); P0 *= a0; P1 *= a1; }
            const size_t o = ((size_t)(bb * 2 + dir) * 68 + c) * DR + ch;
            PH[o] = (f32x2){P0, H0}; PH[o + 1] = (f32x2){P1, H1};
        }
    }
}
__device__ __forceinline__ void scan_pass2(const Ctx& C0) {
    const Ctx C = fresh(C0);
    const f32x2* PH = (const f32x2*)(C.ws + WS_PH); float* CR = (float*)(C.ws + WS_CARRY);
    const int gt = C.vcu * 512 + C.tid;
    if (gt < 2 * 2 * DR) {
        const int bd = gt / DR, ch = gt % DR, dir = bd & 1;
        const f32x2* ph = PH + (size_t)bd * 68 * DR + ch; float* cr = CR + (size_t)bd * 68 * DR + ch;
        float st = 0.f;
#pragma unroll 4
        for (int i = 0; i < 68; ++i) { const int c = dir ? (i < 4 ? 3 - i : 71 - i) : i;
            const f32x2 v = ph[(size_t)c * DR]; cr[(size_t)c * DR] = st; st = v.x * st + v.y; }
    }
}
__device__ __forceinline__ void scan_pass3(const Ctx& C0, int q) {
    const Ctx C = fresh(C0);
    const unsigned short* AB = (const unsigned short*)(C.ws + WS_AB);
    const float* CR = (const float*)(C.ws + WS_CARRY);
    bf16_t* GG = (bf16_t*)(C.ws + WS_GG);
    const int gw = C.vcu * 8 + C.wave, NGW = C.G * 8;
    const size_t ARR = (size_t)QROWS * DR;
    for (int item = gw; item < 2 * 64 * 20; item += NGW) {
        const int bb = item / (64 * 20), rem = item % (64 * 20), c = 4 + rem / 20, ch = (rem % 20) * 128 + 2 * C.lane;
        const int r0 = chunk_row(bb, c);
        const int grow0 = (2 * q + bb) * SEQ + 64 * (c - 4);
        float hf0[64], hf1[64];
        { const unsigned short* A1 = AB + ch; const unsigned short* Bq = AB + ARR + ch;
          const size_t co = ((size_t)(bb * 2 + 0) * 68 + c) * DR + ch;
          float s0 = CR[co], s1 = CR[co + 1];
#pragma unroll
          for (int t = 0; t < 64; ++t) { const unsigned aw = *(const unsigned*)(A1 + (size_t)(r0 + t) * DR), bw = *(const unsigned*)(Bq + (size_t)(r0 + t) * DR);
              s0 = (1.0f - h_lo(aw)) * s0 + h_lo(bw); s1 = (1.0f - h_hi(aw)) * s1 + h_hi(bw); hf0[t] = s0; hf1[t] = s1; } }
        { const unsigned short* A1 = AB + 2 * ARR + ch; const unsigned short* Bq = AB + 3 * ARR + ch;
          const size_t co = ((size_t)(bb * 2 + 1) * 68 + c) * DR + ch;
          float s0 = CR[co], s1 = CR[co + 1];
#pragma unroll
          for (int t = 63; t >= 0; --t) { const unsigned aw = *(const unsigned*)(A1 + (size_t)(r0 + t) * DR), bw = *(const unsigned*)(Bq + (size_t)(r0 + t) * DR);
              s0 = (1.0f - h_lo(aw)) * s0 + h_lo(bw); s1 = (1.0f - h_hi(aw)) * s1 + h_hi(bw);
              unsigned* gp = (unsigned*)(GG + (size_t)(grow0 + t) * DR + ch); const unsigned gw2 = *gp;
              *gp = cvt_pk_bf16((hf0[t] + s0) * bf_lo(gw2), (hf1[t] + s1) * bf_hi(gw2)); } }
    }
}


#define GRID_BAR() xcd_barrier(bar)
template <int LAYER, int F>
__device__ __forceinline__ void ffn_sub(const Ctx& C, const Params& P, const XcdBarrier& bar) {
    using namespace pg8;
    const float* MOD = (const float*)(C.ws + WS_MOD);
    float* X = (float*)(C.ws + WS_X);
    const int cid = (int)blockIdx.x;
    const float* modl = MOD + (size_t)LAYER * 9 * NMOD;
    constexpr int sub = F * 2, lf = LAYER * 2 + F;
    constexpr int Mf = (LAYER == 1 && F == 1) ? TL : T;
    { Gemm g{(const bf16_t*)(C.ws + WS_U), (const bf16_t*)(C.ws + WS_WGU) + (size_t)lf * 11264 * WP2, D, 64, D, (size_t)128, (size_t)32768}; StdOrder S; S.init(Mf, 2 * FF, D, D, D, C.G, cid);
      EpiSwiGLU E{(bf16_t*)(C.ws + WS_H)};
#ifndef NO_GU
      gemm_phase<EpiSwiGLU, StdOrder, true>(C.lds, g, S, E);
#endif
    }
    if constexpr (lf == 0) {
        const int nun = (Mf / 256) * 44, rem = nun % C.G;
        if (rem == 0) prologue_mod(C, P, 1, cid, C.G); else if (cid >= rem) prologue_mod(C, P, 1, cid - rem, C.G - rem);
    }
    GRID_BAR();
    { Gemm g{(const bf16_t*)(C.ws + WS_H), (const bf16_t*)(C.ws + WS_WD) + (size_t)lf * D * WP5, 64, 64, FF, (size_t)32768, (size_t)32768};
      constexpr bool first = (LAYER == 0 && F == 0);
      constexpr int pls = first ? 0 : LAYER * 3 + sub - 1;
      EpiResid<!first> E{first ? PIN(0) : X, first ? PIN(2) : X + (size_t)TL * D, X, modl + (size_t)sub * 3 * D + 2 * D, 0.5f,
                 (const float*)(C.ws + WS_STATS), PIN(6) + (size_t)pls * D, PIN(7) + (size_t)pls * D, (float*)(C.ws + WS_PART)};
#ifndef NO_DOWN
      if constexpr (Mf == T) { SplitOrder S; S.init(64 * HKT, 64 * HKT, FF, C.G, cid); S.kqA = (size_t)(HKT / 4) * 32768; S.kqB = S.kqA; gemm_phase<EpiResid<!first>, SplitOrder, true>(C.lds, g, S, E); }
      else { StdOrder S; S.init(Mf, D, 64 * HKT, 64 * HKT, FF, C.G, cid); gemm_phase<EpiResid<!first>, StdOrder, true>(C.lds, g, S, E); }
#endif
    }
    if constexpr (lf < 3) {
        convert_in_tail(C, P, 0, wc::GU0 + (lf + 1) * 2 * wc::I_G, wc::GU0 + (lf + 2) * 2 * wc::I_G);
        convert_in_tail(C, P, 0, wc::WD0 + (lf + 1) * wc::I_D, wc::WD0 + (lf + 2) * wc::I_D);
    }
    GRID_BAR();
    if constexpr (LAYER == 1 && F == 1) {
        ln_phase(C, TL, PIN(6) + (size_t)(LAYER * 3 + sub) * D, PIN(7) + (size_t)(LAYER * 3 + sub) * D, nullptr, nullptr, POUT(), CtxComb{nullptr, nullptr, nullptr, nullptr, nullptr, 0.f, false});
    } else {
        const float* modn = (F == 0) ? modl + 1 * 3 * D : MOD + (size_t)(LAYER + 1) * 9 * NMOD;
        bf16_t* Un = (F == 0 && LAYER == 1) ? (bf16_t*)(C.ws + WS_ULRU) : (bf16_t*)(C.ws + WS_U);
        constexpr bool first = (LAYER == 0 && F == 0);
        constexpr int pls = first ? 0 : LAYER * 3 + sub - 1;
        ln_phase(C, T, PIN(6) + (size_t)(LAYER * 3 + sub) * D, PIN(7) + (size_t)(LAYER * 3 + sub) * D, modn, Un, nullptr,
                 CtxComb{(const float*)(C.ws + WS_PART), first ? PIN(2) : nullptr, PIN(6) + (size_t)pls * D, PIN(7) + (size_t)pls * D, modl + (size_t)sub * 3 * D + 2 * D + (size_t)8 * NMOD, 0.5f, true});
        GRID_BAR();
    }
}

__device__ __forceinline__ void attn_mixer(const Ctx& C, const Params& P, const XcdBarrier& bar) {
    using namespace pg8;
    const float* modl = (const float*)(C.ws + WS_MOD);
    float* X = (float*)(C.ws + WS_X);
    const int cid = (int)blockIdx.x;
    { Gemm g{(const bf16_t*)(C.ws + WS_U), (const bf16_t*)(C.ws + WS_WQK), D, WP2, D}; StdOrder S; S.init(T, 2 * D, D, WP2, D, C.G, cid);
      EpiQK E{(bf16_t*)(C.ws + WS_Q), (bf16_t*)(C.ws + WS_K), (const float*)(C.ws + WS_TAB)};
#ifndef NO_QK
      gemm_phase<EpiQK, StdOrder, true>(C.lds, g, S, E);
#endif
    }
    { Gemm g{(const bf16_t*)(C.ws + WS_WV), (const bf16_t*)(C.ws + WS_U), WP2, D, D}; StdOrder S; S.init(D, T, WP2, D, D, C.G, C.G - 1 - cid);
      EpiBf16 E{(bf16_t*)(C.ws + WS_VT), T};
#ifndef NO_VT
      gemm_phase<EpiBf16, StdOrder, true>(C.lds, g, S, E);
#endif
    }
    GRID_BAR();
#ifndef NO_ATT
    attn_phase(C, PIN(17));
#endif
    GRID_BAR();
    { Gemm g{(const bf16_t*)(C.ws + WS_O), (const bf16_t*)(C.ws + WS_WO), D, WP2, D}; SplitOrder S; S.init(D, WP2, D, C.G, cid);
      EpiResid<true> E{X, X + (size_t)TL * D, X, modl + 1 * 3 * D + 2 * D, 1.0f, (const float*)(C.ws + WS_STATS), PIN(6), PIN(7), (float*)(C.ws + WS_PART)};
#ifndef NO_WO
      gemm_phase<EpiResid<true>, SplitOrder, true>(C.lds, g, S, E);
#endif
    }
    convert_in_tail(C, P, 0, wc::LRU0, wc::NITEMS);
    GRID_BAR();
    ln_phase(C, T, PIN(6) + (size_t)1 * D, PIN(7) + (size_t)1 * D, modl + 2 * 3 * D, (bf16_t*)(C.ws + WS_U), nullptr,
             CtxComb{(const float*)(C.ws + WS_PART), nullptr, PIN(6), PIN(7), modl + 1 * 3 * D + 2 * D + (size_t)8 * NMOD, 1.0f, true});
    GRID_BAR();
}

__device__ __forceinline__ void lru_mixer(const Ctx& C, const Params& P, const XcdBarrier& bar) {
    using namespace pg8;
    const float* modl = (const float*)(C.ws + WS_MOD) + (size_t)9 * NMOD;
    float* X = (float*)(C.ws + WS_X);
    const int cid = (int)blockIdx.x;
    { Gemm g{(const bf16_t*)(C.ws + WS_ULRU), (const bf16_t*)(C.ws + WS_WIN), D, WP2, D}; StdOrder S; S.init(T, 2 * DR, D, WP2, D, C.G, cid);
      EpiWin E{(bf16_t*)(C.ws + WS_GG), (bf16_t*)(C.ws + WS_XR)};
#ifndef NO_WIN
      gemm_phase<EpiWin, StdOrder, true>(C.lds, g, S, E);
#endif
    }
    GRID_BAR();
#ifndef NO_CONV
    conv_phase(C, PIN(19), PIN(20));
#endif
    GRID_BAR();
#pragma unroll 1
    for (int q = 0; q < 4; ++q) {
        { Gemm g{(const bf16_t*)(C.ws + WS_XC), (const bf16_t*)(C.ws + WS_WAI), DR, 256, 256}; GateOrder S{C.G, cid, q};
          EpiGates E{(const bf16_t*)(C.ws + WS_XC), PIN(22), PIN(24), (const float*)(C.ws + WS_C8), (unsigned short*)(C.ws + WS_AB), q};
#ifndef NO_GATES
          gemm_phase<EpiGates, GateOrder, true>(C.lds, g, S, E);
#endif
        }
        GRID_BAR();
#ifndef NO_SCAN
        scan_pass1(C);
#endif
        GRID_BAR();
#ifndef NO_SCAN
        scan_pass2(C);
#endif
        GRID_BAR();
#ifndef NO_SCAN3
        scan_pass3(C, q);
#endif
        GRID_BAR();
    }
    { Gemm g{(const bf16_t*)(C.ws + WS_GG), (const bf16_t*)(C.ws + WS_WOUT), DR, WPR, DR}; StdOrder S; S.init(TL, D, DR, WPR, DR, C.G, cid);
      EpiResid<true> E{X, X + (size_t)TL * D, X, modl + 1 * 3 * D + 2 * D, 1.0f, (const float*)(C.ws + WS_STATS), PIN(6) + (size_t)3 * D, PIN(7) + (size_t)3 * D, nullptr};
#ifndef NO_WOUT
      gemm_phase<EpiResid<true>, StdOrder, true>(C.lds, g, S, E);
#endif
    }
    GRID_BAR();
    ln_phase(C, TL, PIN(6) + (size_t)4 * D, PIN(7) + (size_t)4 * D, modl + 2 * 3 * D, (bf16_t*)(C.ws + WS_U), nullptr, CtxComb{nullptr, nullptr, nullptr, nullptr, nullptr, 0.f, false});
    GRID_BAR();
}

__global__ void __launch_bounds__(512, 2) fwd_kernel(Params P) {
    extern __shared__ __attribute__((aligned(16))) unsigned char lds_raw[];
    Ctx C;
    C.lds = (LAS unsigned char*)lds_raw; C.ws = P.ws;
    C.tid = threadIdx.x; C.lane = C.tid & 63; C.wave = __builtin_amdgcn_readfirstlane(C.tid >> 6);
    C.G = gridDim.x; { const int bx = blockIdx.x; C.vcu = (C.G % 8 == 0) ? (bx % 8) * (C.G / 8) + bx / 8 : bx; }
    volatile LAS unsigned* MISC = (volatile LAS unsigned*)(C.lds + MISC_OFF);
    if (C.tid < 32) MISC[C.tid] = 0u;
    __syncthreads();
    XcdBarrier bar = xcd_barrier_post((unsigned*)(C.ws + WS_CTL) + CW_BAR, MISC + 8);

#ifndef NO_PRO
    prologue_mod(C, P, 0, C.vcu, C.G);
    prologue_small(C, P);
    { const int w = C.vcu * 8 + C.wave, n = C.G * 8;
      convert_weights(C, P, wc::GU0, wc::GU0 + 2 * wc::I_G, w, n); convert_weights(C, P, wc::WD0, wc::WD0 + wc::I_D, w, n); convert_weights(C, P, wc::ATT0, wc::LRU0, w, n); }
#endif
    GRID_BAR();
    prep_phase(C, P);
    GRID_BAR();


    ffn_sub<0, 0>(C, P, bar);
    attn_mixer(C, P, bar);
    ffn_sub<0, 1>(C, P, bar);
    ffn_sub<1, 0>(C, P, bar);
    lru_mixer(C, P, bar);
    ffn_sub<1, 1>(C, P, bar);
}

extern "C" void kernel_launch(void* const* d_in, const int* in_sizes, int n_in, void* d_out, int out_size, void* d_ws, size_t ws_size, hipStream_t stream) {
    static int grid = 0;
    if (grid == 0) {
        if (n_in != 27 || ws_size < WS_END) { fprintf(stderr, "kernel_launch: unexpected n_in %d / ws_size %zu (need %zu)\n", n_in, ws_size, (size_t)WS_END); grid = -1; return; }
        int dev = 0, cus = 0, per_cu = 0;
        if (hipGetDevice(&dev) != hipSuccess || hipDeviceGetAttribute(&cus, hipDeviceAttributeMultiprocessorCount, dev) != hipSuccess) { grid = -1; return; }
        if (hipFuncSetAttribute((const void*)fwd_kernel, hipFuncAttributeMaxDynamicSharedMemorySize, LDS_BYTES) != hipSuccess) { fprintf(stderr, "kernel_launch: hipFuncSetAttribute failed\n"); grid = -1; return; }
        if (hipOccupancyMaxActiveBlocksPerMultiprocessor(&per_cu, (const void*)fwd_kernel, 512, LDS_BYTES) != hipSuccess || per_cu < 1) fprintf(stderr, "kernel_launch: occupancy query says %d\n", per_cu);
        (void)hipGetLastError();
        grid = cus;
    }
    if (grid < 0) return;
    (void)hipMemsetAsync((char*)d_ws + WS_CTL, 0, CTL_ZERO_BYTES, stream);
    Params p{};
    for (int i = 0; i < 27; ++i) p.in[i] = (const float*)d_in[i];
    p.out = (float*)d_out; p.ws = (unsigned char*)d_ws;
    hipLaunchKernelGGL(fwd_kernel, dim3(grid), dim3(512), LDS_BYTES, stream, p);
}
```

Baseline: 13.98 ms.

## Prefetch rows in LN/modulate loops, register-buffer conv and scan loads, derive lane via mbcnt

Several unrelated latency-hiding changes land at once. The modulate and LN phases software-pipeline the next row's loads, and the conv phase loads all 35 input rows into registers up front. Scan pass2 and pass3 are restructured to preload into register buffers, with pass3 double-buffered. Lane and wave ids are now taken from mbcnt and passed in instead of read from threadIdx, which may cut VGPR pressure. The risks are much higher register use (rw[35], v[68]) that could spill or reduce occupancy, and an LN path whose empty 'if (have) {}' branch may skip the context-combination logic.

```diff
diff --git a/kernel.hip b/kernel.hip
--- a/kernel.hip
+++ b/kernel.hip
@@ -68,6 +68,7 @@
 __device__ __forceinline__ float h_lo(unsigned w) { h2_t v = __builtin_bit_cast(h2_t, w); return (float)v.x; }
 __device__ __forceinline__ float h_hi(unsigned w) { h2_t v = __builtin_bit_cast(h2_t, w); return (float)v.y; }
 __device__ __forceinline__ float fast_sigmoid(float x) { return __builtin_amdgcn_rcpf(1.0f + __builtin_amdgcn_exp2f(-LOG2E * x)); }
+__device__ __forceinline__ int lane_id() { unsigned m = ~0u; asm volatile("" : "+s"(m)); int l = (int)__builtin_amdgcn_mbcnt_hi(m, __builtin_amdgcn_mbcnt_lo(m, 0u)); asm volatile("" : "+v"(l)); return l; }
 __device__ __forceinline__ float wave_sum(float v) {
 #pragma unroll
     for (int o = 1; o < 64; o <<= 1) v += __shfl_xor(v, o);
@@ -88,9 +89,9 @@
 __device__ __forceinline__ unsigned xb_xcc_id() { return (unsigned)__builtin_amdgcn_s_getreg((3 << 11) | 20) & 0xFu; }
 #define XB_SPIN(cond, bar) do { unsigned _sp = 0; while (cond) { __builtin_amdgcn_s_sleep(1); \
     if ((++_sp & 255u) == 0u) { if (xb_ld(&(bar)[XB_TMO])) break; if (_sp > XB_SPIN_CAP) { atomicAdd(&(bar)[XB_TMO], 1u); break; } } } } while (0)
-struct XcdBarrier { unsigned* bar; unsigned x; volatile LAS unsigned* st; };
+struct XcdBarrier { unsigned* bar; unsigned x; volatile LAS unsigned* st; int wave; };
 __device__ __forceinline__ XcdBarrier xcd_barrier_post(unsigned* bar, volatile LAS unsigned* st) {
-    XcdBarrier b; b.bar = bar; b.x = xb_xcc_id(); b.st = st;
+    XcdBarrier b; b.bar = bar; b.x = xb_xcc_id(); b.st = st; b.wave = __builtin_amdgcn_readfirstlane((int)(threadIdx.x >> 6));
     if (threadIdx.x == 0) (void)xb_add(&bar[XB_XCNT(b.x)], 1u);
     return b;
 }
@@ -110,7 +111,7 @@
 __device__ __forceinline__ void xcd_barrier(const XcdBarrier& b) {
     asm volatile("s_waitcnt vmcnt(0)" ::: "memory");
     __syncthreads();
-    if (threadIdx.x == 0) {
+    if (b.wave == 0 && lane_id() == 0) {
         unsigned* bar = b.bar;
         __builtin_amdgcn_s_waitcnt(0);
         unsigned nloc = b.st[0], nx = b.st[1];
@@ -177,9 +178,9 @@
 };
 
 template <class Epi, class Sched, bool ALIGN_EPI>
-__device__ __forceinline__ void gemm_phase(LAS unsigned char* lds, const Gemm g, const Sched& S, const Epi& E) {
-    int tid = threadIdx.x; asm volatile("" : "+v"(tid));
-    const int wid = __builtin_amdgcn_readfirstlane(tid >> 6), lane = tid & 63, wr = wid >> 2, wc = wid & 3, fr = lane & 15, fq = lane >> 4;
+__device__ __forceinline__ void gemm_phase(LAS unsigned char* lds, const Gemm g, const Sched& S, const Epi& E, const int wid0) {
+    int lane = lane_id(); int wid = wid0; asm volatile("" : "+v"(lane), "+s"(wid));
+    const int tid = wid * 64 + lane, wr = wid >> 2, wc = wid & 3, fr = lane & 15, fq = lane >> 4;
     unsigned voffA[2], voffB[2];
 #pragma unroll
     for (int i = 0; i < 2; ++i) { int R, C; stage_rc(tid * 16 + i * 8192, R, C); const int Rb = Epi::PERM ? ((R & ~31) + perm32(R & 31)) : R;
@@ -455,8 +456,7 @@
     int tid, lane, wave, vcu, G;
 };
 
-__device__ __forceinline__ int opaque_tid() { int t = threadIdx.x; asm volatile("" : "+v"(t)); return t; }
-__device__ __forceinline__ Ctx fresh(const Ctx& C0) { Ctx R = C0; const int t = opaque_tid(); R.tid = t; R.lane = t & 63; R.wave = __builtin_amdgcn_readfirstlane(t >> 6); return R; }
+__device__ __forceinline__ Ctx fresh(const Ctx& C0) { Ctx R = C0; int l = lane_id(); int w = C0.wave; asm volatile("" : "+v"(l), "+s"(w)); R.lane = l; R.wave = w; R.tid = w * 64 + l; return R; }
 
 template <bool QKPERM, int TKT = 0>
 __device__ __forceinline__ void transpose_item(const float* W, int ldw, int k0, int n0, bf16_t* WT, int ldo, int orow0, LAS float* scr, int lane) {
@@ -576,14 +576,24 @@
     const float* MOD = (const float*)(C.ws + WS_MOD);
     bf16_t* U = (bf16_t*)(C.ws + WS_U);
     const int gw = C.vcu * 8 + C.wave, NGW = C.G * 8;
+    const float* xin = PIN(0); const float* cin = PIN(2);
+    f32x4 xv[8], nx[8];
+    if (gw < T) { const float* xr = (gw < TL ? xin + (size_t)gw * D : cin + (size_t)(gw - TL) * D) + 4 * C.lane;
+#pragma unroll
+        for (int j = 0; j < 8; ++j) xv[j] = *(const f32x4*)(xr + 256 * j); }
     for (int row = gw; row < T; row += NGW) {
         const int bidx = row < TL ? (row >> 12) : 8;
-        const float* xr = (row < TL ? PIN(0) + (size_t)row * D : PIN(2) + (size_t)(row - TL) * D) + 4 * C.lane;
+        const int nrow = row + NGW;
+        if (nrow < T) { const float* xr = (nrow < TL ? xin + (size_t)nrow * D : cin + (size_t)(nrow - TL) * D) + 4 * C.lane;
+#pragma unroll
+            for (int j = 0; j < 8; ++j) nx[j] = *(const f32x4*)(xr + 256 * j); }
         const float* sh = MOD + (size_t)bidx * NMOD + 4 * C.lane; const float* scl = sh + D;
 #pragma unroll
-        for (int j = 0; j < 8; ++j) { const f32x4 v = *(const f32x4*)(xr + 256 * j), s = *(const f32x4*)(sh + 256 * j), c = *(const f32x4*)(scl + 256 * j);
-            const f32x4 o = v * (c + 1.0f) + s; u32x2 w; w.x = cvt_pk_bf16(o[0], o[1]); w.y = cvt_pk_bf16(o[2], o[3]);
+        for (int j = 0; j < 8; ++j) { const f32x4 v = xv[j], s4 = *(const f32x4*)(sh + 256 * j), c4 = *(const f32x4*)(scl + 256 * j);
+            const f32x4 o = v * (c4 + 1.0f) + s4; u32x2 w; w.x = cvt_pk_bf16(o[0], o[1]); w.y = cvt_pk_bf16(o[2], o[3]);
             *(u32x2*)(U + (size_t)row * D + 256 * j + 4 * C.lane) = w; }
+#pragma unroll
+        for (int j = 0; j < 8; ++j) xv[j] = nx[j];
     }
 }
 
@@ -596,10 +606,19 @@
     f32x4 g[8], b[8];
 #pragma unroll
     for (int j = 0; j < 8; ++j) { g[j] = *(const f32x4*)(lng + 256 * j + 4 * C.lane); b[j] = *(const f32x4*)(lnb + 256 * j + 4 * C.lane); }
+    f32x4 v[8], nv[8]; bool have = false;
+    if (gw < M && !(cc.on && gw >= TL)) { const float* xp = X + (size_t)gw * D + 4 * C.lane;
+#pragma unroll
+        for (int j = 0; j < 8; ++j) v[j] = *(const f32x4*)(xp + 256 * j);
+        have = true; }
     for (int row = gw; row < M; row += NGW) {
         float* xr = X + (size_t)row * D + 4 * C.lane;
-        f32x4 v[8]; float s = 0.f;
-        if (cc.on && row >= TL) {
+        float s = 0.f;
+        const int nrow = row + NGW; const bool nhave = nrow < M && !(cc.on && nrow >= TL);
+        if (nhave) { const float* xp = X + (size_t)nrow * D + 4 * C.lane;
+#pragma unroll
+            for (int j = 0; j < 8; ++j) nv[j] = *(const f32x4*)(xp + 256 * j); }
+        if (have) {   } else if (cc.on && row >= TL) {
             const size_t co = (size_t)(row - TL) * D + 4 * C.lane;
             f32x2 ost = (f32x2){0.f, 1.f}; if (!cc.res_raw) ost = ST[row];
 #pragma unroll
@@ -635,6 +654,9 @@
                 const f32x4 o = v[j] * (c4 + 1.0f) + s4; u32x2 w; w.x = cvt_pk_bf16(o[0], o[1]); w.y = cvt_pk_bf16(o[2], o[3]);
                 *(u32x2*)(U + (size_t)row * D + 256 * j + 4 * C.lane) = w; }
         }
+#pragma unroll
+        for (int j = 0; j < 8; ++j) v[j] = nv[j];
+        have = nhave;
     }
 }
 
@@ -652,8 +674,9 @@
 }
 __device__ __forceinline__ float halfsum(float x) { auto rr = __builtin_amdgcn_permlane32_swap(__float_as_uint(x), __float_as_uint(x), false, false); return __uint_as_float(rr[0]) + __uint_as_float(rr[1]); }
 __device__ __forceinline__ void unit(const Ctx& C, const bf16_t* Q, const bf16_t* Kb, const bf16_t* VT, bf16_t* O, int qrow0, int h, int NT, int krow_ctx, int krow_lat, const float* lamp, const float* subg) {
-    int lane = (int)(threadIdx.x & 63u); asm volatile("" : "+v"(lane));
-    const int wid = __builtin_amdgcn_readfirstlane((int)(threadIdx.x >> 6)), l32 = lane & 31, hi = lane >> 5, qsub = wid >> 1, e = wid & 1;
+    int lane = lane_id(); asm volatile("" : "+v"(lane));
+    int wid = C.wave; asm volatile("" : "+s"(wid));
+    const int l32 = lane & 31, hi = lane >> 5, qsub = wid >> 1, e = wid & 1;
     LAS unsigned char* lds = C.lds;
     unsigned koffl[2], voffl[2];
 #pragma unroll
@@ -826,9 +849,9 @@
     const int gw = C.vcu * 8 + C.wave, NGW = C.G * 8;
     constexpr int NRB = T / 32;
     for (int item = gw; item < NRB * 5; item += NGW) {
-        const int rb = item / 5, cg = item % 5, ch = cg * 512 + 8 * C.lane, r0 = rb * 32;
-        const int seglen = r0 < TL ? SEQ : CTXL; const int sbase = r0 < TL ? (r0 & ~(SEQ - 1)) : TL + ((r0 - TL) & ~(CTXL - 1));
-        const int s0 = r0 - sbase;
+        const int rb = item / 5, cg = item % 5, ch = cg * 512 + 8 * C.lane, r0_ = rb * 32;
+        const int seglen = r0_ < TL ? SEQ : CTXL; const int sbase = r0_ < TL ? (r0_ & ~(SEQ - 1)) : TL + ((r0_ - TL) & ~(CTXL - 1));
+        const int s0 = r0_ - sbase;
         float w[4][8], bias[8];
 #pragma unroll
         for (int j = 0; j < 4; ++j) { const f32x4 a = *(const f32x4*)(cw + j * DR + ch), b = *(const f32x4*)(cw + j * DR + ch + 4);
@@ -837,20 +860,20 @@
         { const f32x4 a = *(const f32x4*)(cb + ch), b = *(const f32x4*)(cb + ch + 4);
 #pragma unroll
           for (int k = 0; k < 4; ++k) { bias[k] = a[k]; bias[4 + k] = b[k]; } }
-        float win[4][8];
-#define CV_LOAD(dst, s) do { const int s_ = (s); u32x4 x_ = (u32x4){0u, 0u, 0u, 0u}; if (s_ >= 0 && s_ < seglen) x_ = *(const u32x4*)(XR + (size_t)(sbase + s_) * DR + ch); \
-        dst[0] = bf_lo(x_.x); dst[1] = bf_hi(x_.x); dst[2] = bf_lo(x_.y); dst[3] = bf_hi(x_.y); dst[4] = bf_lo(x_.z); dst[5] = bf_hi(x_.z); dst[6] = bf_lo(x_.w); dst[7] = bf_hi(x_.w); } while (0)
-        CV_LOAD(win[0], s0 - 2); CV_LOAD(win[1], s0 - 1); CV_LOAD(win[2], s0);
+        u32x4 rw[35];
+#pragma unroll
+        for (int i = 0; i < 35; ++i) { const int s_ = s0 + i - 2; rw[i] = (u32x4){0u, 0u, 0u, 0u}; if (s_ >= 0 && s_ < seglen) rw[i] = *(const u32x4*)(XR + (size_t)(sbase + s_) * DR + ch); }
+#define CV_UNP(dst, x_) do { dst[0] = bf_lo(x_.x); dst[1] = bf_hi(x_.x); dst[2] = bf_lo(x_.y); dst[3] = bf_hi(x_.y); dst[4] = bf_lo(x_.z); dst[5] = bf_hi(x_.z); dst[6] = bf_lo(x_.w); dst[7] = bf_hi(x_.w); } while (0)
+#pragma unroll
         for (int i = 0; i < 32; ++i) {
-            CV_LOAD(win[3], s0 + i + 1);
-            float o[8];
-#pragma unroll
-            for (int k = 0; k < 8; ++k) o[k] = bias[k] + w[0][k] * win[0][k] + w[1][k] * win[1][k] + w[2][k] * win[2][k] + w[3][k] * win[3][k];
+            float r0[8], r1[8], r2[8], r3[8], o[8];
+            CV_UNP(r0, rw[i]); CV_UNP(r1, rw[i + 1]); CV_UNP(r2, rw[i + 2]); CV_UNP(r3, rw[i + 3]);
+#pragma unroll
+            for (int k = 0; k < 8; ++k) o[k] = bias[k] + w[0][k] * r0[k] + w[1][k] * r1[k] + w[2][k] * r2[k] + w[3][k] * r3[k];
             u32x4 ow; ow.x = cvt_pk_bf16(o[0], o[1]); ow.y = cvt_pk_bf16(o[2], o[3]); ow.z = cvt_pk_bf16(o[4], o[5]); ow.w = cvt_pk_bf16(o[6], o[7]);
-            *(u32x4*)(XC + (size_t)(r0 + i) * DR + ch) = ow;
-#pragma unroll
-            for (int k = 0; k < 8; ++k) { win[0][k] = win[1][k]; win[1][k] = win[2][k]; win[2][k] = win[3][k]; }
-        }
+            *(u32x4*)(XC + (size_t)(r0_ + i) * DR + ch) = ow;
+        }
+#undef CV_UNP
 #undef CV_LOAD
     }
 }
@@ -870,7 +893,7 @@
             const unsigned short* A1 = AB + (size_t)(2 * dir) * ((size_t)QROWS * DR) + ch;
             const unsigned short* Bq = AB + (size_t)(2 * dir + 1) * ((size_t)QROWS * DR) + ch;
             float P0 = 1.f, P1 = 1.f, H0 = 0.f, H1 = 0.f;
-#pragma unroll 16
+#pragma unroll
             for (int t = 0; t < 64; ++t) { const int r = r0 + (dir ? 63 - t : t);
                 const unsigned aw = *(const unsigned*)(A1 + (size_t)r * DR), bw = *(const unsigned*)(Bq + (size_t)r * DR);
                 const float a0 = 1.0f - h_lo(aw), a1 = 1.0f - h_hi(aw);
@@ -887,10 +910,12 @@
     if (gt < 2 * 2 * DR) {
         const int bd = gt / DR, ch = gt % DR, dir = bd & 1;
         const f32x2* ph = PH + (size_t)bd * 68 * DR + ch; float* cr = CR + (size_t)bd * 68 * DR + ch;
+        f32x2 v[68];
+#pragma unroll
+        for (int i = 0; i < 68; ++i) { const int c = dir ? (i < 4 ? 3 - i : 71 - i) : i; v[i] = ph[(size_t)c * DR]; }
         float st = 0.f;
-#pragma unroll 4
-        for (int i = 0; i < 68; ++i) { const int c = dir ? (i < 4 ? 3 - i : 71 - i) : i;
-            const f32x2 v = ph[(size_t)c * DR]; cr[(size_t)c * DR] = st; st = v.x * st + v.y; }
+#pragma unroll
+        for (int i = 0; i < 68; ++i) { const int c = dir ? (i < 4 ? 3 - i : 71 - i) : i; cr[(size_t)c * DR] = st; st = v[i].x * st + v[i].y; }
     }
 }
 __device__ __forceinline__ void scan_pass3(const Ctx& C0, int q) {
@@ -914,11 +939,21 @@
         { const unsigned short* A1 = AB + 2 * ARR + ch; const unsigned short* Bq = AB + 3 * ARR + ch;
           const size_t co = ((size_t)(bb * 2 + 1) * 68 + c) * DR + ch;
           float s0 = CR[co], s1 = CR[co + 1];
-#pragma unroll
-          for (int t = 63; t >= 0; --t) { const unsigned aw = *(const unsigned*)(A1 + (size_t)(r0 + t) * DR), bw = *(const unsigned*)(Bq + (size_t)(r0 + t) * DR);
-              s0 = (1.0f - h_lo(aw)) * s0 + h_lo(bw); s1 = (1.0f - h_hi(aw)) * s1 + h_hi(bw);
-              unsigned* gp = (unsigned*)(GG + (size_t)(grow0 + t) * DR + ch); const unsigned gw2 = *gp;
-              *gp = cvt_pk_bf16((hf0[t] + s0) * bf_lo(gw2), (hf1[t] + s1) * bf_hi(gw2)); } }
+          unsigned awb[2][8], bwb[2][8], ggb[2][8];
+#define P3_LOAD(buf, blk) do { _Pragma("unroll") for (int k_ = 0; k_ < 8; ++k_) { const int t_ = (blk) * 8 + k_; awb[buf][k_] = *(const unsigned*)(A1 + (size_t)(r0 + t_) * DR); bwb[buf][k_] = *(const unsigned*)(Bq + (size_t)(r0 + t_) * DR); \
+              ggb[buf][k_] = *(const unsigned*)(GG + (size_t)(grow0 + t_) * DR + ch); } } while (0)
+          P3_LOAD(0, 7);
+#pragma unroll
+          for (int blk = 7; blk >= 0; --blk) {
+              const int cb = (7 - blk) & 1;
+              if (blk > 0) { if (cb == 0) P3_LOAD(1, blk - 1); else P3_LOAD(0, blk - 1); }
+#pragma unroll
+              for (int k = 7; k >= 0; --k) { const int t = blk * 8 + k; const unsigned aw = awb[cb][k], bw = bwb[cb][k], gw2 = ggb[cb][k];
+                  s0 = (1.0f - h_lo(aw)) * s0 + h_lo(bw); s1 = (1.0f - h_hi(aw)) * s1 + h_hi(bw);
+                  *(unsigned*)(GG + (size_t)(grow0 + t) * DR + ch) = cvt_pk_bf16((hf0[t] + s0) * bf_lo(gw2), (hf1[t] + s1) * bf_hi(gw2)); }
+          }
+#undef P3_LOAD
+        }
     }
 }
 
@@ -936,7 +971,7 @@
     { Gemm g{(const bf16_t*)(C.ws + WS_U), (const bf16_t*)(C.ws + WS_WGU) + (size_t)lf * 11264 * WP2, D, 64, D, (size_t)128, (size_t)32768}; StdOrder S; S.init(Mf, 2 * FF, D, D, D, C.G, cid);
       EpiSwiGLU E{(bf16_t*)(C.ws + WS_H)};
 #ifndef NO_GU
-      gemm_phase<EpiSwiGLU, StdOrder, true>(C.lds, g, S, E);
+      gemm_phase<EpiSwiGLU, StdOrder, true>(C.lds, g, S, E, C.wave);
 #endif
     }
     if constexpr (lf == 0) {
@@ -950,8 +985,8 @@
       EpiResid<!first> E{first ? PIN(0) : X, first ? PIN(2) : X + (size_t)TL * D, X, modl + (size_t)sub * 3 * D + 2 * D, 0.5f,
                  (const float*)(C.ws + WS_STATS), PIN(6) + (size_t)pls * D, PIN(7) + (size_t)pls * D, (float*)(C.ws + WS_PART)};
 #ifndef NO_DOWN
-      if constexpr (Mf == T) { SplitOrder S; S.init(64 * HKT, 64 * HKT, FF, C.G, cid); S.kqA = (size_t)(HKT / 4) * 32768; S.kqB = S.kqA; gemm_phase<EpiResid<!first>, SplitOrder, true>(C.lds, g, S, E); }
-      else { StdOrder S; S.init(Mf, D, 64 * HKT, 64 * HKT, FF, C.G, cid); gemm_phase<EpiResid<!first>, StdOrder, true>(C.lds, g, S, E); }
+      if constexpr (Mf == T) { SplitOrder S; S.init(64 * HKT, 64 * HKT, FF, C.G, cid); S.kqA = (size_t)(HKT / 4) * 32768; S.kqB = S.kqA; gemm_phase<EpiResid<!first>, SplitOrder, true>(C.lds, g, S, E, C.wave); }
+      else { StdOrder S; S.init(Mf, D, 64 * HKT, 64 * HKT, FF, C.G, cid); gemm_phase<EpiResid<!first>, StdOrder, true>(C.lds, g, S, E, C.wave); }
 #endif
     }
     if constexpr (lf < 3) {
@@ -980,13 +1015,13 @@
     { Gemm g{(const bf16_t*)(C.ws + WS_U), (const bf16_t*)(C.ws + WS_WQK), D, WP2, D}; StdOrder S; S.init(T, 2 * D, D, WP2, D, C.G, cid);
       EpiQK E{(bf16_t*)(C.ws + WS_Q), (bf16_t*)(C.ws + WS_K), (const float*)(C.ws + WS_TAB)};
 #ifndef NO_QK
-      gemm_phase<EpiQK, StdOrder, true>(C.lds, g, S, E);
+      gemm_phase<EpiQK, StdOrder, true>(C.lds, g, S, E, C.wave);
 #endif
     }
     { Gemm g{(const bf16_t*)(C.ws + WS_WV), (const bf16_t*)(C.ws + WS_U), WP2, D, D}; StdOrder S; S.init(D, T, WP2, D, D, C.G, C.G - 1 - cid);
       EpiBf16 E{(bf16_t*)(C.ws + WS_VT), T};
 #ifndef NO_VT
-      gemm_phase<EpiBf16, StdOrder, true>(C.lds, g, S, E);
+      gemm_phase<EpiBf16, StdOrder, true>(C.lds, g, S, E, C.wave);
 #endif
     }
     GRID_BAR();
@@ -997,7 +1032,7 @@
     { Gemm g{(const bf16_t*)(C.ws + WS_O), (const bf16_t*)(C.ws + WS_WO), D, WP2, D}; SplitOrder S; S.init(D, WP2, D, C.G, cid);
       EpiResid<true> E{X, X + (size_t)TL * D, X, modl + 1 * 3 * D + 2 * D, 1.0f, (const float*)(C.ws + WS_STATS), PIN(6), PIN(7), (float*)(C.ws + WS_PART)};
 #ifndef NO_WO
-      gemm_phase<EpiResid<true>, SplitOrder, true>(C.lds, g, S, E);
+      gemm_phase<EpiResid<true>, SplitOrder, true>(C.lds, g, S, E, C.wave);
 #endif
     }
     convert_in_tail(C, P, 0, wc::LRU0, wc::NITEMS);
@@ -1015,7 +1050,7 @@
     { Gemm g{(const bf16_t*)(C.ws + WS_ULRU), (const bf16_t*)(C.ws + WS_WIN), D, WP2, D}; StdOrder S; S.init(T, 2 * DR, D, WP2, D, C.G, cid);
       EpiWin E{(bf16_t*)(C.ws + WS_GG), (bf16_t*)(C.ws + WS_XR)};
 #ifndef NO_WIN
-      gemm_phase<EpiWin, StdOrder, true>(C.lds, g, S, E);
+      gemm_phase<EpiWin, StdOrder, true>(C.lds, g, S, E, C.wave);
 #endif
     }
     GRID_BAR();
@@ -1028,7 +1063,7 @@
         { Gemm g{(const bf16_t*)(C.ws + WS_XC), (const bf16_t*)(C.ws + WS_WAI), DR, 256, 256}; GateOrder S{C.G, cid, q};
           EpiGates E{(const bf16_t*)(C.ws + WS_XC), PIN(22), PIN(24), (const float*)(C.ws + WS_C8), (unsigned short*)(C.ws + WS_AB), q};
 #ifndef NO_GATES
-          gemm_phase<EpiGates, GateOrder, true>(C.lds, g, S, E);
+          gemm_phase<EpiGates, GateOrder, true>(C.lds, g, S, E, C.wave);
 #endif
         }
         GRID_BAR();
@@ -1048,7 +1083,7 @@
     { Gemm g{(const bf16_t*)(C.ws + WS_GG), (const bf16_t*)(C.ws + WS_WOUT), DR, WPR, DR}; StdOrder S; S.init(TL, D, DR, WPR, DR, C.G, cid);
       EpiResid<true> E{X, X + (size_t)TL * D, X, modl + 1 * 3 * D + 2 * D, 1.0f, (const float*)(C.ws + WS_STATS), PIN(6) + (size_t)3 * D, PIN(7) + (size_t)3 * D, nullptr};
 #ifndef NO_WOUT
-      gemm_phase<EpiResid<true>, StdOrder, true>(C.lds, g, S, E);
+      gemm_phase<EpiResid<true>, StdOrder, true>(C.lds, g, S, E, C.wave);
 #endif
     }
     GRID_BAR();
```

Result: faster. 13.51 ms (-3.4%).
